# Kernel tuning notes

Hardware: AMD Instinct MI355X
Metric: run time of the kernel (lower is better)

Reference implementation:

```python
"""One inference step of a hybrid diffusion / flow-matching trunk (DEPTH layers, shared weights for two request groups).

Layer pattern: even layers run a bidirectional mLSTM matrix memory (mixer A) and an order-2 bidirectional Hyena
long convolution (mixer B) as parallel head groups behind ONE combined input projection and ONE output projection;
odd layers run 2-D neighbourhood attention over the latent grid (mixer C). Every layer ends with a gated ConvFFN.
Pre-RMSNorm before every sub-layer, adaLN shift/scale/gate from SiLU(c) (latents) or SiLU(c_ctx) (context),
plain residual adds, one final RMSNorm.

Context = un-noised prefix through the same weights: context tokens read only context tokens; latent tokens read
all context tokens (attention: context keys joined into the same softmax; mLSTM: latent scans start from the final
context scan state of the same direction; convolutions: separate sequences).

Inputs:
  x_prompt (BATCH, SEQ, D_MODEL)            context tokens of new requests (group i)
  x_sample (DEC_BATCH, DEC_SEQ, D_MODEL)    noisy latent grid tokens (group ii), row = t // GRID_W, col = t % GRID_W
  state_mlstm_C (DEC_BATCH, N_EVEN, 2, MLSTM_HEADS, MLSTM_HD, MLSTM_HD)  final context matrix memory [fwd, bwd]
  state_mlstm_n (DEC_BATCH, N_EVEN, 2, MLSTM_HEADS, MLSTM_HD)            final context normaliser
  state_mlstm_m (DEC_BATCH, N_EVEN, 2, MLSTM_HEADS)                      final running-max stabiliser
  cache_na_k, cache_na_v (DEC_BATCH, N_ODD, NA_HEADS, PAST_LEN, NA_HD)    context keys / values
  c (DEC_BATCH, D_MODEL) conditioning, c_ctx (D_MODEL,) learned context modulation vector, then weights.
Returns the tuple
  (y_prompt (BATCH, SEQ, D_MODEL), y_sample (DEC_BATCH, DEC_SEQ, D_MODEL),
   new_state_mlstm_C (BATCH, N_EVEN, 2, MLSTM_HEADS, MLSTM_HD, MLSTM_HD),
   new_state_mlstm_n (BATCH, N_EVEN, 2, MLSTM_HEADS, MLSTM_HD),
   new_state_mlstm_m (BATCH, N_EVEN, 2, MLSTM_HEADS),
   new_cache_na_k (BATCH, N_ODD, NA_HEADS, SEQ, NA_HD), new_cache_na_v (BATCH, N_ODD, NA_HEADS, SEQ, NA_HD))
"""
import math
import jax, jax.numpy as jnp
from jax import lax

D_MODEL = 1024
BATCH = 16
SEQ = 256
DEPTH = 2
DEC_BATCH = 4
DEC_SEQ = 2048
PAST_LEN = 512

GRID_W = 64
N_EVEN = (DEPTH + 1) // 2
N_ODD = DEPTH // 2
MLSTM_HEADS = 4
MLSTM_WIDTH = D_MODEL // 2
MLSTM_HD = MLSTM_WIDTH // MLSTM_HEADS
MLSTM_CHUNK = 64
HYENA_WIDTH = D_MODEL // 2
N_BANDS = 16
FILTER_EMB = 2 * N_BANDS + 1
FILTER_HIDDEN = 64
DECAY_FAST = 0.3
DECAY_SLOW = 1.5
DECAY_TARGET = 1e-2
NA_HEADS = 16
NA_HD = D_MODEL // NA_HEADS
NA_KH = 8
NA_KW = 16
Q_BLOCK = 128
FF = 2816
CONV_W = 3
EPS = 1e-6
IN_AB = 4 * MLSTM_WIDTH + 4 * MLSTM_HEADS + 3 * HYENA_WIDTH


F32 = jnp.float32


def rmsnorm(x, g):
    x32 = x.astype(F32)
    y = x32 * lax.rsqrt(jnp.mean(x32 * x32, axis=-1, keepdims=True) + EPS)
    return (y * g.astype(F32)).astype(x.dtype)


def dwconv3(x, w):
    xp = jnp.pad(x, ((0, 0), (1, 1), (0, 0)))
    return xp[:, :-2] * w[0] + xp[:, 1:-1] * w[1] + xp[:, 2:] * w[2]


def adaln(cvec, w, b):
    mod = jax.nn.silu(cvec) @ w + b
    return jnp.split(mod[:, None, :], 6, axis=-1)


def mlstm_chunked(q, k, v, ig, lf, C0, n0, m0):
    B, H, L, d = q.shape
    nc = L // MLSTM_CHUNK

    def to_chunks(t):
        return jnp.moveaxis(t.reshape((B, H, nc, MLSTM_CHUNK) + t.shape[3:]), 2, 0)

    lower = jnp.tril(jnp.ones((MLSTM_CHUNK, MLSTM_CHUNK), dtype=bool))

    def step(carry, xs):
        C, n, m = carry
        qc, kc, vc, ic, fc = xs
        b = jnp.cumsum(fc, axis=-1)
        dmat = jnp.where(lower, b[..., :, None] - b[..., None, :] + ic[..., None, :], -jnp.inf)
        m_inter = b + m[..., None]
        m_t = jnp.maximum(m_inter, jnp.max(dmat, axis=-1))
        s = jnp.exp(dmat - m_t[..., None]) * jnp.einsum('bhtd,bhsd->bhts', qc, kc)
        sc = jnp.exp(m_inter - m_t)
        num = sc[..., None] * jnp.einsum('bhtd,bhde->bhte', qc, C) + jnp.einsum('bhts,bhse->bhte', s, vc)
        den = sc * jnp.einsum('bhtd,bhd->bht', qc, n) + jnp.sum(s, axis=-1)
        hc = num / jnp.maximum(jnp.abs(den), jnp.exp(-m_t))[..., None]
        b_end = b[..., -1]
        to_end = b_end[..., None] - b + ic
        m_new = jnp.maximum(b_end + m, jnp.max(to_end, axis=-1))
        w = jnp.exp(to_end - m_new[..., None])
        decay = jnp.exp(b_end + m - m_new)
        C_new = decay[..., None, None] * C + jnp.einsum('bhs,bhsd,bhse->bhde', w, kc, vc)
        n_new = decay[..., None] * n + jnp.einsum('bhs,bhsd->bhd', w, kc)
        return (C_new, n_new, m_new), hc

    xs = (to_chunks(q), to_chunks(k), to_chunks(v), to_chunks(ig), to_chunks(lf))
    (C, n, m), hs = lax.scan(step, (C0, n0, m0), xs)
    return jnp.moveaxis(hs, 0, 2).reshape(B, H, L, d), (C, n, m)


def mlstm_bidir(q, k, v, gates, state0):
    B, L, _ = q.shape

    def heads(t):
        return t.astype(F32).reshape(B, L, MLSTM_HEADS, MLSTM_HD).transpose(0, 2, 1, 3)

    qh, kh, vh = heads(q), heads(k) * (MLSTM_HD ** -0.5), heads(v)
    g = gates.astype(F32).transpose(0, 2, 1)
    i_f, f_f, i_b, f_b = jnp.split(g, 4, axis=1)
    C0, n0, m0 = state0[0].astype(F32), state0[1].astype(F32), state0[2].astype(F32)
    h_f, (Cf, nf, mf) = mlstm_chunked(qh, kh, vh, i_f, jax.nn.log_sigmoid(f_f), C0[:, 0], n0[:, 0], m0[:, 0])

    def flip(t):
        return jnp.flip(t, axis=2)

    h_b, (Cb, nb, mb) = mlstm_chunked(flip(qh), flip(kh), flip(vh), flip(i_b), flip(jax.nn.log_sigmoid(f_b)),
                                      C0[:, 1], n0[:, 1], m0[:, 1])
    h = h_f + flip(h_b)
    state = (jnp.stack([Cf, Cb], axis=1), jnp.stack([nf, nb], axis=1), jnp.stack([mf, mb], axis=1))
    return h, state


def hyena_filters(L, w1, b1, w2, b2, w3, freq):
    t = jnp.linspace(0.0, 1.0, L, dtype=F32)[:, None]
    wpos = 2.0 * math.pi * jnp.arange(L, dtype=F32)[:, None] / L
    bands = jnp.linspace(1e-4, N_BANDS - 1, N_BANDS, dtype=F32)[None, :]
    z = jnp.concatenate([t, jnp.cos(bands * wpos), -jnp.sin(bands * wpos)], axis=-1)
    fr = freq.astype(F32)
    hdn = jnp.sin(fr * (z @ w1.astype(F32) + b1.astype(F32)))
    hdn = jnp.sin(fr * (hdn @ w2.astype(F32) + b2.astype(F32)))
    filt = hdn @ w3.astype(F32)
    max_decay = math.log(DECAY_TARGET) / DECAY_FAST
    min_decay = math.log(DECAY_TARGET) / DECAY_SLOW
    deltas = jnp.abs(jnp.linspace(min_decay, max_decay, HYENA_WIDTH, dtype=F32))
    decay = jnp.exp(-t * jnp.concatenate([deltas, deltas])[None, :])
    filt = filt * decay
    return filt[:, :HYENA_WIDTH], filt[:, HYENA_WIDTH:]


def long_conv_bidir(u, h_past, h_future):
    B, L, C = u.shape
    two_sided = jnp.concatenate([h_past, jnp.zeros((1, C), F32), h_future[1:][::-1]], axis=0)
    U = jnp.fft.rfft(u, n=2 * L, axis=1)
    K = jnp.fft.rfft(two_sided, axis=0)
    return jnp.fft.irfft(U * K[None], n=2 * L, axis=1)[:, :L]


def mixer_ab(h, state0, w_in, b_gates, w_conv_qk, g_head, w_conv_hy, w_f1, b_f1, w_f2, b_f2, w_f3, freq,
             hy_bias, w_out):
    B, L, _ = h.shape
    MW = MLSTM_WIDTH
    proj = h @ w_in
    qk_raw = proj[..., :2 * MW]
    v_m = proj[..., 2 * MW:3 * MW]
    o_pre = proj[..., 3 * MW:4 * MW]
    gates = proj[..., 4 * MW:4 * MW + 4 * MLSTM_HEADS] + b_gates
    hy = proj[..., 4 * MW + 4 * MLSTM_HEADS:]
    qk = jax.nn.silu(dwconv3(qk_raw, w_conv_qk))
    hm, state = mlstm_bidir(qk[..., :MW], qk[..., MW:], v_m, gates, state0)
    hm = hm * lax.rsqrt(jnp.mean(hm * hm, axis=-1, keepdims=True) + EPS)
    hm = hm.transpose(0, 2, 1, 3).reshape(B, L, MW) * g_head.astype(F32)
    y_m = (hm * jax.nn.sigmoid(o_pre.astype(F32))).astype(h.dtype)
    hy = dwconv3(hy, w_conv_hy)
    v_h, x1, x2 = jnp.split(hy, 3, axis=-1)
    u = (x1 * v_h).astype(F32)
    h_past, h_future = hyena_filters(L, w_f1, b_f1, w_f2, b_f2, w_f3, freq)
    y_h = x2.astype(F32) * (long_conv_bidir(u, h_past, h_future) + hy_bias.astype(F32) * u)
    out = jnp.concatenate([y_m, y_h.astype(h.dtype)], axis=-1) @ w_out
    return out, (state[0].astype(h.dtype), state[1].astype(h.dtype), state[2].astype(h.dtype))


def na_heads(t):
    B, L, _ = t.shape
    return t.reshape(B, L, NA_HEADS, NA_HD).transpose(0, 2, 1, 3)


def dense_attention(q, k, v):
    B, H, L, d = q.shape
    nb = L // Q_BLOCK
    qb = jnp.moveaxis(q.reshape(B, H, nb, Q_BLOCK, d), 2, 0)

    def block(qi):
        s = jnp.einsum('bhqd,bhkd->bhqk', qi, k).astype(F32) * (d ** -0.5)
        p = jax.nn.softmax(s, axis=-1)
        return jnp.einsum('bhqk,bhkd->bhqd', p.astype(v.dtype), v)

    o = lax.map(block, qb)
    return jnp.moveaxis(o, 0, 2).reshape(B, H, L, d)


def mixer_c_context(h, w_in, w_out):
    B, L, _ = h.shape
    q, k, v = jnp.split(h @ w_in, 3, axis=-1)
    q, k, v = na_heads(q), na_heads(k), na_heads(v)
    o = dense_attention(q, k, v)
    return o.transpose(0, 2, 1, 3).reshape(B, L, D_MODEL) @ w_out, k, v


def na_attention(q, k, v, k_ctx, v_ctx, rpb):
    B, H, L, d = q.shape
    R = L // GRID_W
    kh = min(NA_KH, R)
    rows = jnp.arange(R)
    cols = jnp.arange(GRID_W)
    r_start = jnp.clip(rows - kh // 2, 0, R - kh)
    key_rows = r_start[:, None] + jnp.arange(kh)[None, :]
    c_start = jnp.clip(cols - NA_KW // 2, 0, GRID_W - NA_KW)
    col_mask = (cols[None, :] >= c_start[:, None]) & (cols[None, :] < c_start[:, None] + NA_KW)
    qg = q.reshape(B, H, R, GRID_W, d) * (d ** -0.5)
    kg = k.reshape(B, H, R, GRID_W, d)[:, :, key_rows]
    vg = v.reshape(B, H, R, GRID_W, d)[:, :, key_rows]
    s_loc = jnp.einsum('bhrqd,bhrjwd->bhrqjw', qg, kg).astype(F32)
    idx_r = key_rows - rows[:, None] + (NA_KH - 1)
    idx_c = jnp.clip(cols[None, :] - cols[:, None] + (NA_KW - 1), 0, 2 * NA_KW - 2)
    bias = rpb[:, idx_r[:, None, :, None], idx_c[None, :, None, :]]
    s_loc = jnp.where(col_mask[:, None, :], s_loc + bias.astype(F32)[None], -jnp.inf)
    s_ctx = jnp.einsum('bhrqd,bhnd->bhrqn', qg, k_ctx).astype(F32)
    n_loc = kh * GRID_W
    s = jnp.concatenate([s_loc.reshape(B, H, R, GRID_W, n_loc), s_ctx], axis=-1)
    p = jax.nn.softmax(s, axis=-1).astype(v.dtype)
    p_loc = p[..., :n_loc].reshape(B, H, R, GRID_W, kh, GRID_W)
    p_ctx = p[..., n_loc:]
    o = jnp.einsum('bhrqjw,bhrjwd->bhrqd', p_loc, vg) + jnp.einsum('bhrqn,bhnd->bhrqd', p_ctx, v_ctx)
    return o.reshape(B, H, L, d)


def mixer_c_latent(h, k_ctx, v_ctx, w_in, rpb, w_out):
    B, L, _ = h.shape
    q, k, v = jnp.split(h @ w_in, 3, axis=-1)
    o = na_attention(na_heads(q), na_heads(k), na_heads(v), k_ctx, v_ctx, rpb)
    return o.transpose(0, 2, 1, 3).reshape(B, L, D_MODEL) @ w_out


def conv_ffn(h, w_up, w_conv, w_down):
    a, g = jnp.split(h @ w_up, 2, axis=-1)
    return (jax.nn.gelu(dwconv3(a, w_conv)) * g) @ w_down


def setup_inputs(seed: int = 0) -> dict:
    key = jax.random.key(seed)
    ks = jax.random.split(key, 40)

    def nrm(i, shape, scale):
        return jax.random.normal(ks[i], shape, F32) * scale

    D = D_MODEL
    H = MLSTM_HEADS
    gate_noise = nrm(10, (N_EVEN, 4, H), 0.1)
    f_bias = jnp.linspace(3.0, 6.0, H, dtype=F32)[None, :]
    b_gates = jnp.concatenate([gate_noise[:, 0], gate_noise[:, 1] + f_bias,
                               gate_noise[:, 2], gate_noise[:, 3] + f_bias], axis=-1)
    return {
        'x_prompt': nrm(0, (BATCH, SEQ, D), 1.0),
        'x_sample': nrm(1, (DEC_BATCH, DEC_SEQ, D), 1.0),
        'state_mlstm_C': nrm(2, (DEC_BATCH, N_EVEN, 2, H, MLSTM_HD, MLSTM_HD), 0.1),
        'state_mlstm_n': nrm(3, (DEC_BATCH, N_EVEN, 2, H, MLSTM_HD), 0.1),
        'state_mlstm_m': nrm(4, (DEC_BATCH, N_EVEN, 2, H), 0.5),
        'cache_na_k': nrm(5, (DEC_BATCH, N_ODD, NA_HEADS, PAST_LEN, NA_HD), 1.0),
        'cache_na_v': nrm(6, (DEC_BATCH, N_ODD, NA_HEADS, PAST_LEN, NA_HD), 1.0),
        'c': nrm(7, (DEC_BATCH, D), 1.0),
        'c_ctx': nrm(8, (D,), 1.0),
        'w_ada': nrm(9, (DEPTH, D, 6 * D), D ** -0.5),
        'b_ada': nrm(11, (DEPTH, 6 * D), 0.02),
        'g_mix': 1.0 + nrm(12, (DEPTH, D), 0.05),
        'g_ffn': 1.0 + nrm(13, (DEPTH, D), 0.05),
        'g_final': 1.0 + nrm(14, (D,), 0.05),
        'w_in_ab': nrm(15, (N_EVEN, D, IN_AB), D ** -0.5),
        'b_gates': b_gates,
        'w_conv_qk': nrm(16, (N_EVEN, CONV_W, 2 * MLSTM_WIDTH), 0.5),
        'g_mlstm': 1.0 + nrm(17, (N_EVEN, MLSTM_WIDTH), 0.05),
        'w_conv_hy': nrm(18, (N_EVEN, CONV_W, 3 * HYENA_WIDTH), 0.5),
        'w_filt1': nrm(19, (N_EVEN, FILTER_EMB, FILTER_HIDDEN), FILTER_EMB ** -0.5),
        'b_filt1': nrm(20, (N_EVEN, FILTER_HIDDEN), 0.1),
        'w_filt2': nrm(21, (N_EVEN, FILTER_HIDDEN, FILTER_HIDDEN), FILTER_HIDDEN ** -0.5),
        'b_filt2': nrm(22, (N_EVEN, FILTER_HIDDEN), 0.1),
        'w_filt3': nrm(23, (N_EVEN, FILTER_HIDDEN, 2 * HYENA_WIDTH), 0.01),
        'filt_freq': 1.0 + nrm(24, (N_EVEN, FILTER_HIDDEN), 0.1),
        'hyena_bias': nrm(25, (N_EVEN, HYENA_WIDTH), 0.5),
        'w_out_ab': nrm(26, (N_EVEN, D, D), D ** -0.5),
        'w_in_c': nrm(27, (N_ODD, D, 3 * D), D ** -0.5),
        'rpb_c': nrm(28, (N_ODD, NA_HEADS, 2 * NA_KH - 1, 2 * NA_KW - 1), 0.1),
        'w_out_c': nrm(29, (N_ODD, D, D), D ** -0.5),
        'w_up': nrm(30, (DEPTH, D, 2 * FF), D ** -0.5),
        'w_conv_ffn': nrm(31, (DEPTH, CONV_W, FF), 0.5),
        'w_down': nrm(32, (DEPTH, FF, D), FF ** -0.5),
    }


def reference(x_prompt, x_sample, state_mlstm_C, state_mlstm_n, state_mlstm_m, cache_na_k, cache_na_v, c, c_ctx,
              w_ada, b_ada, g_mix, g_ffn, g_final, w_in_ab, b_gates, w_conv_qk, g_mlstm, w_conv_hy,
              w_filt1, b_filt1, w_filt2, b_filt2, w_filt3, filt_freq, hyena_bias, w_out_ab,
              w_in_c, rpb_c, w_out_c, w_up, w_conv_ffn, w_down):
    xp, xs = x_prompt, x_sample
    Bp = xp.shape[0]
    zero_state = (jnp.zeros((Bp, 2, MLSTM_HEADS, MLSTM_HD, MLSTM_HD), xp.dtype),
                  jnp.zeros((Bp, 2, MLSTM_HEADS, MLSTM_HD), xp.dtype),
                  jnp.zeros((Bp, 2, MLSTM_HEADS), xp.dtype))
    new_C, new_n, new_m, new_k, new_v = [], [], [], [], []
    for l in range(DEPTH):
        sh_p1, sc_p1, gt_p1, sh_p2, sc_p2, gt_p2 = adaln(c_ctx[None, :], w_ada[l], b_ada[l])
        sh_s1, sc_s1, gt_s1, sh_s2, sc_s2, gt_s2 = adaln(c, w_ada[l], b_ada[l])
        hp = rmsnorm(xp, g_mix[l]) * (1.0 + sc_p1) + sh_p1
        hs = rmsnorm(xs, g_mix[l]) * (1.0 + sc_s1) + sh_s1
        e = l // 2
        if l % 2 == 0:
            ab = (w_in_ab[e], b_gates[e], w_conv_qk[e], g_mlstm[e], w_conv_hy[e], w_filt1[e], b_filt1[e],
                  w_filt2[e], b_filt2[e], w_filt3[e], filt_freq[e], hyena_bias[e], w_out_ab[e])
            op, (Cp, np_, mp) = mixer_ab(hp, zero_state, *ab)
            os_, _ = mixer_ab(hs, (state_mlstm_C[:, e], state_mlstm_n[:, e], state_mlstm_m[:, e]), *ab)
            new_C.append(Cp)
            new_n.append(np_)
            new_m.append(mp)
        else:
            op, kp, vp = mixer_c_context(hp, w_in_c[e], w_out_c[e])
            os_ = mixer_c_latent(hs, cache_na_k[:, e], cache_na_v[:, e], w_in_c[e], rpb_c[e], w_out_c[e])
            new_k.append(kp)
            new_v.append(vp)
        xp = xp + gt_p1 * op
        xs = xs + gt_s1 * os_
        xp = xp + gt_p2 * conv_ffn(rmsnorm(xp, g_ffn[l]) * (1.0 + sc_p2) + sh_p2, w_up[l], w_conv_ffn[l], w_down[l])
        xs = xs + gt_s2 * conv_ffn(rmsnorm(xs, g_ffn[l]) * (1.0 + sc_s2) + sh_s2, w_up[l], w_conv_ffn[l], w_down[l])
    y_prompt = rmsnorm(xp, g_final)
    y_sample = rmsnorm(xs, g_final)
    new_state_mlstm_C = jnp.stack(new_C, axis=1)
    new_state_mlstm_n = jnp.stack(new_n, axis=1)
    new_state_mlstm_m = jnp.stack(new_m, axis=1)
    new_cache_na_k = jnp.stack(new_k, axis=1)
    new_cache_na_v = jnp.stack(new_v, axis=1)
    return (y_prompt, y_sample, new_state_mlstm_C, new_state_mlstm_n, new_state_mlstm_m, new_cache_na_k, new_cache_na_v)
```

## Files before the change

### kernel.hip

```cpp
#include <hip/hip_runtime.h>
#include <cstdio>
#include <cstdint>
namespace pg8 {
#define PG8_LAS __attribute__((address_space(3)))
typedef unsigned short bf16_t;
typedef short bf16x8 __attribute__((ext_vector_type(8)));
typedef float f32x4 __attribute__((ext_vector_type(4)));
typedef unsigned u32x4 __attribute__((ext_vector_type(4)));
constexpr int BM = 256, BK = 64, HALF = 128, HTB = HALF * BK * 2  , STAGE_BYTES = 8 * HTB, NXCD = 8, WGM = 8;

__host__ __device__ __forceinline__ int lds_byte(int r, int c) { const int st = (r >> 4) * 2 + (c >> 5), rr = r & 15, cc = c & 31, ob = rr * 64 + cc * 2; return st * 1024 + (ob ^ (((ob >> 9) & 1) << 5)); }
__host__ __device__ __forceinline__ void stage_rc(int b, int& R, int& C) { const int st = b / 1024, sb = b % 1024, swz = sb ^ (((sb >> 9) & 1) << 5); R = (st >> 1) * 16 + swz / 64; C = (st & 1) * 32 + (swz % 64) / 2; }
__host__ __device__ __forceinline__ int perm32(int rho) { const int n = rho >> 4, i = rho & 15; return 8 * (i >> 2) + 4 * n + (i & 3); }

struct Unit { int pm, pn; };
struct Gemm { const bf16_t* A; const bf16_t* Bt; int M, N, K; };

struct StaticOrder {
    int nM, nN, nwg, G, c;
    __host__ __device__ void init(int M, int N, int G_, int c_) { nM = M / BM; nN = N / BM; nwg = nM * nN; G = G_; c = c_; }
    __host__ __device__ __forceinline__ bool next(int i, Unit& u) const {
        const long L = (long)i * G + c; if (L >= nwg) return false;
        int wgid = (int)L; { const int q = nwg / NXCD, r = nwg % NXCD, xcd = wgid % NXCD, off = wgid / NXCD; wgid = (xcd < r ? xcd * (q + 1) : r * (q + 1) + (xcd - r) * q) + off; }
        const int nig = WGM * nN, gid = wgid / nig, fm = gid * WGM, gsz = (nM - fm) < WGM ? (nM - fm) : WGM;
        u.pm = fm + ((wgid % nig) % gsz); u.pn = (wgid % nig) / gsz; return true;
    }
    __device__ __forceinline__ void a_ready(const Unit&) const {}
    __device__ __forceinline__ void done(const Unit&) const {}
};

__device__ __forceinline__ unsigned cvt_pk_bf16(float lo, float hi) { unsigned r; asm volatile("v_cvt_pk_bf16_f32 %0, %1, %2" : "=v"(r) : "v"(lo), "v"(hi)); return r; }
typedef float f32x2 __attribute__((ext_vector_type(2)));
__device__ __forceinline__ f32x2 gelu_pk(f32x2 v) {
    const f32x2 av = __builtin_elementwise_abs(v), d = av * 0.2316418882f + 1.0f;
    f32x2 t; t.x = __builtin_amdgcn_rcpf(d.x); t.y = __builtin_amdgcn_rcpf(d.y);
    f32x2 q = t * 0.5307027145f + (-0.7265760135f); q = q * t + 0.7107068705f; q = q * t + (-0.142248368f); q = q * t + 0.127414796f; q = q * t;
    const f32x2 s = (v * v) * (-0.72134752044f);
    f32x2 e; e.x = __builtin_amdgcn_exp2f(s.x); e.y = __builtin_amdgcn_exp2f(s.y);
    const f32x2 m = v * (q * e), r = v - m;
    f32x2 o; o.x = v.x < 0.f ? m.x : r.x; o.y = v.y < 0.f ? m.y : r.y; return o;
}

template <int ACT  > struct EpiBf16 {
    static constexpr bool PERM = true, AFTER_DRAIN = false; static_assert(ACT == 0 || ACT == 1, "EpiBf16: ACT is 0 (none) or 1 (gelu_pk)");
    bf16_t* O; int ldc; const float* bias; int split_cols; size_t split_stride; float scale0;
    __device__ __forceinline__ void operator()(const f32x4 (&acc)[2][2][4][2], const Unit& u, int wr, int wc, int fr, int fq) const {
        const int row0 = u.pm * BM + wr * 64 + fr; int colt = u.pn * BM; bf16_t* base = O;
        float sc = 1.f; if (split_cols) { const int t = colt / split_cols; base += (size_t)t * split_stride; colt -= t * split_cols; if (t == 0) sc = scale0; }
        const int col0 = colt + wc * 32 + 8 * fq, bcol0 = u.pn * BM + wc * 32 + 8 * fq;
        f32x4 bv[2][2];
#pragma unroll
        for (int bj = 0; bj < 2; ++bj)
#pragma unroll
            for (int n = 0; n < 2; ++n) bv[bj][n] = bias ? *(const f32x4*)(bias + bcol0 + bj * HALF + 4 * n) : (f32x4){0.f, 0.f, 0.f, 0.f};
#pragma unroll
        for (int ai = 0; ai < 2; ++ai)
#pragma unroll
            for (int m = 0; m < 4; ++m) { bf16_t* rowp = base + (size_t)(row0 + ai * HALF + m * 16) * ldc + col0;
#pragma unroll
                for (int bj = 0; bj < 2; ++bj) { f32x4 v0 = acc[ai][bj][m][0] + bv[bj][0], v1 = acc[ai][bj][m][1] + bv[bj][1];
                    if (ACT == 1) { f32x2 a = gelu_pk((f32x2){v0[0], v0[1]}), b = gelu_pk((f32x2){v0[2], v0[3]}), c = gelu_pk((f32x2){v1[0], v1[1]}), d = gelu_pk((f32x2){v1[2], v1[3]});
                        v0 = (f32x4){a.x, a.y, b.x, b.y}; v1 = (f32x4){c.x, c.y, d.x, d.y}; }
                    v0 = v0 * sc; v1 = v1 * sc; u32x4 w; w.x = cvt_pk_bf16(v0[0], v0[1]); w.y = cvt_pk_bf16(v0[2], v0[3]); w.z = cvt_pk_bf16(v1[0], v1[1]); w.w = cvt_pk_bf16(v1[2], v1[3]);
                    *(u32x4*)(rowp + bj * HALF) = w; } }
    }
};
typedef float f32x2e __attribute__((ext_vector_type(2)));
typedef __bf16 bf2e __attribute__((ext_vector_type(2)));
__device__ __forceinline__ unsigned pkbf(float lo, float hi) { f32x2e v = {lo, hi}; bf2e b = __builtin_convertvector(v, bf2e); return __builtin_bit_cast(unsigned, b); }
struct EpiProj {
    static constexpr bool PERM = true, AFTER_DRAIN = false;
    bf16_t* O; int ldc; float* gates; int gate_pn;
    __device__ __forceinline__ void operator()(const f32x4 (&acc)[2][2][4][2], const Unit& u, int wr, int wc, int fr, int fq) const {
        const int row0 = u.pm * BM + wr * 64 + fr, col0 = u.pn * BM + wc * 32 + 8 * fq;
        const bool gt = (u.pn == gate_pn) && (wc == 0) && (fq < 2);
#pragma unroll
        for (int ai = 0; ai < 2; ++ai)
#pragma unroll
            for (int m = 0; m < 4; ++m) { const int row = row0 + ai * HALF + m * 16; bf16_t* rowp = O + (size_t)row * ldc + col0;
#pragma unroll
                for (int bj = 0; bj < 2; ++bj) { const f32x4 v0 = acc[ai][bj][m][0], v1 = acc[ai][bj][m][1];
                    u32x4 w; w.x = pkbf(v0[0], v0[1]); w.y = pkbf(v0[2], v0[3]); w.z = pkbf(v1[0], v1[1]); w.w = pkbf(v1[2], v1[3]);
                    *(u32x4*)(rowp + bj * HALF) = w;
                    if (bj == 0 && gt) { *(f32x4*)(gates + (size_t)row * 16 + 8 * fq) = v0; *(f32x4*)(gates + (size_t)row * 16 + 8 * fq + 4) = v1; } } }
    }
};
struct EpiDelta {
    static constexpr bool PERM = true, AFTER_DRAIN = false;
    bf16_t* Dl; const float* gate5;
    __device__ __forceinline__ void operator()(const f32x4 (&acc)[2][2][4][2], const Unit& u, int wr, int wc, int fr, int fq) const {
        const int row0 = u.pm * BM + wr * 64 + fr, col0 = u.pn * BM + wc * 32 + 8 * fq;
        const int v = u.pm < 16 ? 4 : ((u.pm - 16) >> 3);
        const float* g = gate5 + (size_t)v * 6144;
        f32x4 gv[2][2];
#pragma unroll
        for (int bj = 0; bj < 2; ++bj)
#pragma unroll
            for (int n = 0; n < 2; ++n) gv[bj][n] = *(const f32x4*)(g + col0 + bj * HALF + 4 * n);
#pragma unroll
        for (int ai = 0; ai < 2; ++ai)
#pragma unroll
            for (int m = 0; m < 4; ++m) { bf16_t* rowp = Dl + (size_t)(row0 + ai * HALF + m * 16) * 1024 + col0;
#pragma unroll
                for (int bj = 0; bj < 2; ++bj) { const f32x4 v0 = acc[ai][bj][m][0] * gv[bj][0], v1 = acc[ai][bj][m][1] * gv[bj][1];
                    u32x4 w; w.x = pkbf(v0[0], v0[1]); w.y = pkbf(v0[2], v0[3]); w.z = pkbf(v1[0], v1[1]); w.w = pkbf(v1[2], v1[3]);
                    *(u32x4*)(rowp + bj * HALF) = w; } }
    }
};
struct EpiQKV {
    static constexpr bool PERM = true, AFTER_DRAIN = false;
    bf16_t* Q; size_t qkv_stride;
    __device__ __forceinline__ void operator()(const f32x4 (&acc)[2][2][4][2], const Unit& u, int wr, int wc, int fr, int fq) const {
        const int t = u.pn >> 2; const int colt = (u.pn & 3) * BM;
        bf16_t* base = Q + (size_t)t * qkv_stride; const float sc = t == 0 ? 0.18033688011112042f : 1.0f;
        const int row0 = u.pm * BM + wr * 64 + fr, col0 = colt + wc * 32 + 8 * fq;
#pragma unroll
        for (int ai = 0; ai < 2; ++ai)
#pragma unroll
            for (int m = 0; m < 4; ++m) { const int row = row0 + ai * HALF + m * 16; bf16_t* rowp = base + (size_t)row * 1024 + col0;
#pragma unroll
                for (int bj = 0; bj < 2; ++bj) { const f32x4 v0 = acc[ai][bj][m][0] * sc, v1 = acc[ai][bj][m][1] * sc;
                    u32x4 w; w.x = pkbf(v0[0], v0[1]); w.y = pkbf(v0[2], v0[3]); w.z = pkbf(v1[0], v1[1]); w.w = pkbf(v1[2], v1[3]);
                    *(u32x4*)(rowp + bj * HALF) = w; } }
    }
};
template <int CTRL> __device__ __forceinline__ float dpp_mov(float old, float src) {
    return __builtin_bit_cast(float, __builtin_amdgcn_update_dpp(__builtin_bit_cast(int, old), __builtin_bit_cast(int, src), CTRL, 0xF, 0xF, false)); }
struct EpiFfn {
    static constexpr bool PERM = true, AFTER_DRAIN = false;
    bf16_t* act; const float* wconv; float* abnd; float* gbnd; PG8_LAS float* xch;
    __device__ __forceinline__ void operator()(const f32x4 (&acc)[2][2][4][2], const Unit& u, int wr, int wc, int fr, int fq) const {
        constexpr int FFW = 2816;
        const int cl = 32 * wc + 8 * fq, col8 = 128 * u.pn + cl;
        float w0[8], w1[8], w2[8];
        { const f32x4 a0 = *(const f32x4*)(wconv + col8), a1 = *(const f32x4*)(wconv + col8 + 4), b0 = *(const f32x4*)(wconv + FFW + col8), b1 = *(const f32x4*)(wconv + FFW + col8 + 4),
                      c0 = *(const f32x4*)(wconv + 2 * FFW + col8), c1 = *(const f32x4*)(wconv + 2 * FFW + col8 + 4);
#pragma unroll
          for (int i = 0; i < 4; ++i) { w0[i] = a0[i]; w0[4 + i] = a1[i]; w1[i] = b0[i]; w1[4 + i] = b1[i]; w2[i] = c0[i]; w2[4 + i] = c1[i]; } }
#pragma unroll
        for (int ai = 0; ai < 2; ++ai) { const int s = ai * 2 + wr;
            if (fr == 0) { *(PG8_LAS f32x4*)(xch + (s * 2 + 0) * 128 + cl) = acc[ai][0][0][0]; *(PG8_LAS f32x4*)(xch + (s * 2 + 0) * 128 + cl + 4) = acc[ai][0][0][1]; }
            if (fr == 15) { *(PG8_LAS f32x4*)(xch + (s * 2 + 1) * 128 + cl) = acc[ai][0][3][0]; *(PG8_LAS f32x4*)(xch + (s * 2 + 1) * 128 + cl + 4) = acc[ai][0][3][1]; } }
        asm volatile("s_waitcnt lgkmcnt(0)" ::: "memory"); __builtin_amdgcn_s_barrier(); asm volatile("" ::: "memory");
#pragma unroll
        for (int ai = 0; ai < 2; ++ai) { const int s = ai * 2 + wr;
            f32x4 up[2], dn[2];
#pragma unroll
            for (int n = 0; n < 2; ++n) { up[n] = s > 0 ? *(const PG8_LAS f32x4*)(xch + ((s - 1) * 2 + 1) * 128 + cl + 4 * n) : (f32x4){0.f, 0.f, 0.f, 0.f};
                                          dn[n] = s < 3 ? *(const PG8_LAS f32x4*)(xch + ((s + 1) * 2 + 0) * 128 + cl + 4 * n) : (f32x4){0.f, 0.f, 0.f, 0.f}; }
#pragma unroll
            for (int m = 0; m < 4; ++m) { const int row = u.pm * BM + ai * HALF + wr * 64 + m * 16 + fr; float o[8];
#pragma unroll
                for (int n = 0; n < 2; ++n)
#pragma unroll
                    for (int i = 0; i < 4; ++i) { const float cur = acc[ai][0][m][n][i];
                        const float pold = m > 0 ? dpp_mov<0x121>(0.f, acc[ai][0][m > 0 ? m - 1 : 0][n][i]) : up[n][i];
                        const float prev = dpp_mov<0x111>(pold, cur);
                        const float nold = m < 3 ? dpp_mov<0x12F>(0.f, acc[ai][0][m < 3 ? m + 1 : 3][n][i]) : dn[n][i];
                        const float next = dpp_mov<0x101>(nold, cur);
                        const float v = w0[4 * n + i] * prev + w1[4 * n + i] * cur + w2[4 * n + i] * next;
                        const float u2 = v * (-2.3022081981f + -0.1029432396f * v * v);
                        o[4 * n + i] = v * __builtin_amdgcn_rcpf(1.f + __builtin_amdgcn_exp2f(u2)) * acc[ai][1][m][n][i]; }
                const bool edge = (s == 0 && m == 0 && fr == 0) || (s == 3 && m == 3 && fr == 15);
                if (!edge) { u32x4 w; w.x = pkbf(o[0], o[1]); w.y = pkbf(o[2], o[3]); w.z = pkbf(o[4], o[5]); w.w = pkbf(o[6], o[7]); *(u32x4*)(act + (size_t)row * FFW + col8) = w; }
                if (s == 0 && m == 0 && fr < 2) { float* p = abnd + ((size_t)(u.pm * 4 + fr)) * FFW + col8; *(f32x4*)p = acc[ai][0][m][0]; *(f32x4*)(p + 4) = acc[ai][0][m][1];
                    if (fr == 0) { float* q = gbnd + ((size_t)(u.pm * 2 + 0)) * FFW + col8; *(f32x4*)q = acc[ai][1][m][0]; *(f32x4*)(q + 4) = acc[ai][1][m][1]; } }
                if (s == 3 && m == 3 && fr >= 14) { float* p = abnd + ((size_t)(u.pm * 4 + 2 + (fr - 14))) * FFW + col8; *(f32x4*)p = acc[ai][0][m][0]; *(f32x4*)(p + 4) = acc[ai][0][m][1];
                    if (fr == 15) { float* q = gbnd + ((size_t)(u.pm * 2 + 1)) * FFW + col8; *(f32x4*)q = acc[ai][1][m][0]; *(f32x4*)(q + 4) = acc[ai][1][m][1]; } }
            }
        }
    }
};
template <class Epi, class Sched, bool ALIGN_EPI = false, bool SP2 = false>
__device__ __forceinline__ void gemm_phase(PG8_LAS unsigned char* lds, const Gemm g, const Sched& S, const Epi& E) {
    const int tid = threadIdx.x, wid = __builtin_amdgcn_readfirstlane(tid >> 6), lane = tid & 63, wr = wid >> 2, wc = wid & 3, fr = lane & 15, fq = lane >> 4;
    const int K = g.K, nt = K / BK;
    unsigned voffA[2], voffB[2];
#pragma unroll
    for (int i = 0; i < 2; ++i) { int R, C; stage_rc(tid * 16 + i * 8192, R, C); const int Rb = Epi::PERM ? ((R & ~31) + perm32(R & 31)) : R;
        voffA[i] = (unsigned)(R * K + C) * 2u; voffB[i] = (unsigned)(Rb * K + C) * 2u; }
    const size_t kstep = (size_t)(BK * 2);
    const size_t hstep = (size_t)HALF * K * 2;
    const size_t tstep = 2 * hstep;
    const unsigned ldsw = (unsigned)wid * 1024u;
    const int aoff = lds_byte(wr * 64 + fr, fq * 8), boff = lds_byte(wc * 32 + fr, fq * 8);
#define PG8_SA(b, h) (((b) * 2 + (h)) * HTB)
#define PG8_SB(b, h) ((4 + (b) * 2 + (h)) * HTB)
#define PG8_STAGE(bufoff, gbase, voff) do { _Pragma("unroll") for (int _i = 0; _i < 2; ++_i) \
        __builtin_amdgcn_global_load_lds((const unsigned*)((const char*)(gbase) + (voff)[_i]), (PG8_LAS unsigned*)(lds + (bufoff) + ldsw + _i * 8192), 16, 0, 0); } while (0)
#define PG8_LDA(dst, b, h) do { _Pragma("unroll") for (int m = 0; m < 4; ++m) _Pragma("unroll") for (int k = 0; k < 2; ++k) dst[m][k] = *(const PG8_LAS bf16x8*)(lds + PG8_SA(b, h) + aoff + m * 2048 + k * 1024); } while (0)
#define PG8_LDB(dst, b, h) do { _Pragma("unroll") for (int n = 0; n < 2; ++n) _Pragma("unroll") for (int k = 0; k < 2; ++k) dst[n][k] = *(const PG8_LAS bf16x8*)(lds + PG8_SB(b, h) + boff + n * 2048 + k * 1024); } while (0)
#define PG8_MMA(ai, bj, At, Bt) do { __builtin_amdgcn_s_setprio(1); _Pragma("unroll") for (int m = 0; m < 4; ++m) _Pragma("unroll") for (int n = 0; n < 2; ++n) _Pragma("unroll") for (int k = 0; k < 2; ++k) \
        acc[ai][bj][m][n] = __builtin_amdgcn_mfma_f32_16x16x32_bf16(Bt[n][k], At[m][k], acc[ai][bj][m][n], 0, 0, 0); __builtin_amdgcn_s_setprio(0); } while (0)
#define PG8_WAIT_V(n) asm volatile("s_waitcnt vmcnt(" #n ")" ::: "memory")
#define PG8_WAIT_L(n) asm volatile("s_waitcnt lgkmcnt(" #n ")" ::: "memory")
#define PG8_BAR __builtin_amdgcn_s_barrier()
#define PG8_SCHED __builtin_amdgcn_sched_barrier(0)
    Unit cur, nxt; int ui = 0;
    if (!S.next(0, cur)) return;
    f32x4 acc[2][2][4][2];
#pragma unroll
    for (int a = 0; a < 2; ++a)
#pragma unroll
        for (int b = 0; b < 2; ++b)
#pragma unroll
            for (int m = 0; m < 4; ++m)
#pragma unroll
                for (int n = 0; n < 2; ++n) acc[a][b][m][n] = (f32x4){0.f, 0.f, 0.f, 0.f};
    bf16x8 At[4][2], B0[2][2], B1[2][2];
    const char* cA = (const char*)g.A + (size_t)cur.pm * tstep; const char* cB = (const char*)g.Bt + (size_t)cur.pn * tstep;
    S.a_ready(cur);
    if constexpr (SP2) {
        PG8_STAGE(PG8_SB(0, 0), cB, voffB); PG8_STAGE(PG8_SB(0, 1), cB + hstep, voffB); PG8_STAGE(PG8_SA(0, 0), cA, voffA); PG8_STAGE(PG8_SA(0, 1), cA + hstep, voffA);
        if (wr == 1) PG8_BAR;
        PG8_WAIT_V(2); PG8_BAR;
        PG8_STAGE(PG8_SB(1, 0), cB + kstep, voffB); PG8_STAGE(PG8_SA(1, 0), cA + kstep, voffA); PG8_STAGE(PG8_SB(1, 1), cB + hstep + kstep, voffB);
        PG8_WAIT_V(6); PG8_BAR;
    } else {
        PG8_STAGE(PG8_SB(0, 0), cB, voffB); PG8_STAGE(PG8_SA(0, 0), cA, voffA); PG8_STAGE(PG8_SB(0, 1), cB + hstep, voffB); PG8_STAGE(PG8_SA(0, 1), cA + hstep, voffA);
        if (wr == 1) PG8_BAR;
        PG8_WAIT_V(4); PG8_BAR;
        PG8_STAGE(PG8_SB(1, 0), cB + kstep, voffB); PG8_STAGE(PG8_SA(1, 0), cA + kstep, voffA); PG8_STAGE(PG8_SB(1, 1), cB + hstep + kstep, voffB);
        PG8_WAIT_V(6); PG8_BAR;
    }
    for (;;) {
        const bool has_next = S.next(ui + 1, nxt);
        const char* nA = has_next ? (const char*)g.A + (size_t)nxt.pm * tstep : cA; const char* nB = has_next ? (const char*)g.Bt + (size_t)nxt.pn * tstep : cB;
        for (int t = 0; t < nt; t += 2) {
            const bool last = (t == nt - 2);
            const char* a1 = cA + (size_t)(t + 1) * kstep;
            const char* a2 = last ? nA : cA + (size_t)(t + 2) * kstep; const char* b2 = last ? nB : cB + (size_t)(t + 2) * kstep;
            const char* a3 = a2 + kstep; const char* b3 = b2 + kstep;
            if (last && has_next) S.a_ready(nxt);
            if constexpr (SP2) {
            PG8_LDB(B0, 0, 0); PG8_LDB(B1, 0, 1); PG8_SCHED; PG8_LDA(At, 0, 0); PG8_STAGE(PG8_SA(1, 1), a1 + hstep, voffA);
            PG8_WAIT_V(8); PG8_WAIT_L(0); PG8_BAR; PG8_MMA(0, 0, At, B0); PG8_MMA(0, 1, At, B1); PG8_BAR; PG8_SCHED;
            PG8_LDA(At, 0, 1); PG8_STAGE(PG8_SB(0, 0), b2, voffB); PG8_STAGE(PG8_SB(0, 1), b2 + hstep, voffB); PG8_STAGE(PG8_SA(0, 0), a2, voffA);
            PG8_WAIT_V(8); PG8_WAIT_L(0); PG8_BAR; PG8_MMA(1, 0, At, B0); PG8_MMA(1, 1, At, B1); PG8_BAR; PG8_SCHED;
            PG8_LDB(B0, 1, 0); PG8_LDB(B1, 1, 1); PG8_SCHED; PG8_LDA(At, 1, 0); PG8_STAGE(PG8_SA(0, 1), a2 + hstep, voffA);
            PG8_WAIT_V(8); PG8_WAIT_L(0); PG8_BAR; PG8_MMA(0, 0, At, B0); PG8_MMA(0, 1, At, B1); PG8_BAR; PG8_SCHED;
            PG8_LDA(At, 1, 1); PG8_STAGE(PG8_SB(1, 0), b3, voffB); PG8_STAGE(PG8_SB(1, 1), b3 + hstep, voffB); PG8_STAGE(PG8_SA(1, 0), a3, voffA);
            PG8_WAIT_V(8); PG8_WAIT_L(0); PG8_BAR; PG8_MMA(1, 0, At, B0); PG8_MMA(1, 1, At, B1); PG8_BAR; PG8_SCHED;
            } else {
            PG8_LDB(B0, 0, 0); PG8_SCHED; PG8_LDA(At, 0, 0); PG8_STAGE(PG8_SA(1, 1), a1 + hstep, voffA);
            PG8_WAIT_L(8); PG8_BAR; PG8_WAIT_L(0); PG8_MMA(0, 0, At, B0); PG8_BAR; PG8_SCHED;
            PG8_LDB(B1, 0, 1); PG8_STAGE(PG8_SB(0, 0), b2, voffB);
            PG8_BAR; PG8_WAIT_L(0); PG8_MMA(0, 1, At, B1); PG8_BAR;
            PG8_LDA(At, 0, 1); PG8_STAGE(PG8_SA(0, 0), a2, voffA);
            PG8_BAR; PG8_WAIT_L(0); PG8_MMA(1, 0, At, B0); PG8_BAR; PG8_SCHED;
            PG8_STAGE(PG8_SB(0, 1), b2 + hstep, voffB);
            PG8_WAIT_V(6); PG8_BAR; PG8_MMA(1, 1, At, B1); PG8_BAR;
            PG8_LDB(B0, 1, 0); PG8_SCHED; PG8_LDA(At, 1, 0); PG8_STAGE(PG8_SA(0, 1), a2 + hstep, voffA);
            PG8_WAIT_L(8); PG8_BAR; PG8_WAIT_L(0); PG8_MMA(0, 0, At, B0); PG8_BAR; PG8_SCHED;
            PG8_LDB(B1, 1, 1); PG8_STAGE(PG8_SB(1, 0), b3, voffB);
            PG8_BAR; PG8_WAIT_L(0); PG8_MMA(0, 1, At, B1); PG8_BAR;
            PG8_LDA(At, 1, 1); PG8_STAGE(PG8_SA(1, 0), a3, voffA);
            PG8_BAR; PG8_WAIT_L(0); PG8_MMA(1, 0, At, B0); PG8_BAR; PG8_SCHED;
            PG8_STAGE(PG8_SB(1, 1), b3 + hstep, voffB);
            PG8_WAIT_V(6); PG8_BAR; PG8_MMA(1, 1, At, B1); PG8_BAR;
            }
        }
        if constexpr (ALIGN_EPI) { if (wr == 0) PG8_BAR; }
        if constexpr (!Epi::AFTER_DRAIN) { E(acc, cur, wr, wc, fr, fq); S.done(cur); }
        if (!has_next) break;
#pragma unroll
        for (int a = 0; a < 2; ++a)
#pragma unroll
            for (int b = 0; b < 2; ++b)
#pragma unroll
                for (int m = 0; m < 4; ++m)
#pragma unroll
                    for (int n = 0; n < 2; ++n) acc[a][b][m][n] = (f32x4){0.f, 0.f, 0.f, 0.f};
        cur = nxt; cA = nA; cB = nB; ++ui;
        if constexpr (ALIGN_EPI) { if (wr == 1) PG8_BAR; }
    }
    PG8_WAIT_V(0);
    if constexpr (!ALIGN_EPI) { if (wr == 0) PG8_BAR; }
    PG8_BAR;
    if constexpr (Epi::AFTER_DRAIN) { E.fused(acc, cur, wr, wc, fr, fq, lds, wid, lane); S.done(cur); }
#undef PG8_SA
#undef PG8_SB
#undef PG8_STAGE
#undef PG8_LDA
#undef PG8_LDB
#undef PG8_MMA
#undef PG8_WAIT_V
#undef PG8_WAIT_L
#undef PG8_BAR
#undef PG8_SCHED
}
}
#define GAS __attribute__((address_space(1)))
#define LAS __attribute__((address_space(3)))
#define DI __device__ __forceinline__
typedef unsigned short bf16;
typedef float f32x2 __attribute__((ext_vector_type(2)));
typedef float f32x4 __attribute__((ext_vector_type(4)));
typedef float f32x16 __attribute__((ext_vector_type(16)));
typedef short bf16x8 __attribute__((ext_vector_type(8)));
typedef unsigned u32x2 __attribute__((ext_vector_type(2)));
typedef unsigned u32x4 __attribute__((ext_vector_type(4)));
#define MFMA32(a, b, c) __builtin_amdgcn_mfma_f32_32x32x16_bf16((a), (b), (c), 0, 0, 0)

#ifndef MK_ONE_LAUNCH
#define MK_ONE_LAUNCH 1
#endif
namespace mk {
constexpr int NWAVES = 8, NTHR = 512;
constexpr int D = 1024, M = 12288, MPR = 4096;
constexpr int NPROJ = 3840, FF = 2816;
constexpr float EPS = 1e-6f;
constexpr int NPHASES = 18;
constexpr size_t OFF_C = 12582912, OFF_N = 14680064, OFF_MM = 14696448, OFF_K = 14696576, OFF_V = 18890880;
constexpr size_t MiB = 1u << 20;
constexpr size_t WS_CTL = 0, CTL_ZERO_BYTES = 1 * MiB;
constexpr size_t WS_MODP = 105 * MiB;
constexpr size_t WS_MODF = 5 * MiB;
constexpr size_t WS_GATES = 6 * MiB;
constexpr size_t WS_AS = 7 * MiB, WS_MS = 7 * MiB + 512 * 1024, WS_BS = 8 * MiB;
constexpr size_t WS_H2 = 10 * MiB;
constexpr size_t WS_NS = 9 * MiB;
constexpr size_t WS_R2048 = 12 * MiB;
constexpr size_t WS_R256 = 16 * MiB;
constexpr size_t WS_CK = 22 * MiB, WS_CV = 26 * MiB;
constexpr size_t WS_WAB = 30 * MiB, WS_WOAB = 38 * MiB, WS_WC = 40 * MiB, WS_WOC = 46 * MiB, WS_WUP = 48 * MiB, WS_WDN = 70 * MiB;
constexpr size_t WS_H = 81 * MiB;
constexpr size_t WS_BIG = 105 * MiB;
constexpr size_t WS_PROJ = WS_BIG;
constexpr size_t WS_QB = 195 * MiB, WS_KB = 207 * MiB;
constexpr size_t WS_UT = 219 * MiB;
constexpr size_t WS_X2T = 231 * MiB;
constexpr size_t WS_FG = 171 * MiB;
constexpr size_t WS_ABND = 140 * MiB, WS_GBND = 144 * MiB;
constexpr size_t WS_Q1 = WS_BIG, WS_K1 = 129 * MiB, WS_V1 = 153 * MiB;
constexpr size_t WS_DL = WS_BIG;
constexpr size_t WS_END = 256 * MiB;
constexpr int CW_BAR = 4096;
constexpr int RING_BYTES = 131072, LDSCTL_OFF = RING_BYTES, MISC_OFF = LDSCTL_OFF + 320, XCH_OFF = RING_BYTES + 1024, LDS_BYTES = 147456;

DI float bf2f(unsigned short b) { return __uint_as_float((unsigned)b << 16); }
DI unsigned pk2(float lo, float hi) { return pg8::pkbf(lo, hi); }
DI void unpack8(const u32x4 v, float (&f)[8]) {
    f[0] = __uint_as_float(v.x << 16); f[1] = __uint_as_float(v.x & 0xffff0000u); f[2] = __uint_as_float(v.y << 16); f[3] = __uint_as_float(v.y & 0xffff0000u);
    f[4] = __uint_as_float(v.z << 16); f[5] = __uint_as_float(v.z & 0xffff0000u); f[6] = __uint_as_float(v.w << 16); f[7] = __uint_as_float(v.w & 0xffff0000u); }
DI u32x4 pack8(const float (&f)[8]) { u32x4 w; w.x = pk2(f[0], f[1]); w.y = pk2(f[2], f[3]); w.z = pk2(f[4], f[5]); w.w = pk2(f[6], f[7]); return w; }
DI float rcp_f(float x) { return __builtin_amdgcn_rcpf(x); }
DI float exp2_f(float x) { return __builtin_amdgcn_exp2f(x); }
DI float silu_f(float x) { return x * rcp_f(1.f + exp2_f(-1.4426950408889634f * x)); }
DI float sigm_f(float x) { return rcp_f(1.f + exp2_f(-1.4426950408889634f * x)); }
DI float gelu_tanh_f(float x) { const float u2 = x * (-2.3022081986f + -0.1029432396f * x * x); return x * rcp_f(1.f + exp2_f(u2)); }
DI float logsig_f(float x) { return fminf(x, 0.f) - log1pf(__expf(-fabsf(x))); }
DI float wave_sum(float v) {
#pragma unroll
    for (int o = 1; o < 64; o <<= 1) v += __shfl_xor(v, o);
    return v; }
#define LDS_WAIT() asm volatile("s_waitcnt lgkmcnt(0)" ::: "memory")

#define XB_TMO      128
#define XB_XCNT(j)  (256  + 64 * (j))
#define XB_XSUB(j)  (1280 + 64 * (j))
#define XB_XGEN(j)  (2304 + 64 * (j))
#define XB_TOP      3328
#define XB_TOPGEN   3392
#define XCD_BAR_WORDS 3456
#define XB_SPIN_CAP (1u << 20)
DI unsigned xb_ld(unsigned* p)              { return __hip_atomic_load(p, __ATOMIC_RELAXED, __HIP_MEMORY_SCOPE_AGENT); }
DI unsigned xb_add(unsigned* p, unsigned v) { return __hip_atomic_fetch_add(p, v, __ATOMIC_RELAXED, __HIP_MEMORY_SCOPE_AGENT); }
DI unsigned xb_xcc_id() { return (unsigned)__builtin_amdgcn_s_getreg((3 << 11) | 20) & 0xFu; }
#define XB_SPIN(cond, bar) do { unsigned _sp = 0; while (cond) { __builtin_amdgcn_s_sleep(1); \
    if ((++_sp & 255u) == 0u) { if (xb_ld(&(bar)[XB_TMO])) break; if (_sp > XB_SPIN_CAP) { atomicAdd(&(bar)[XB_TMO], 1u); break; } } } } while (0)
struct XcdBarrier { unsigned* bar; unsigned x; volatile LAS unsigned* st; };
DI XcdBarrier xcd_barrier_post(unsigned* bar, volatile LAS unsigned* st) {
    XcdBarrier b; b.bar = bar; b.x = xb_xcc_id(); b.st = st;
    if (threadIdx.x == 0) (void)xb_add(&bar[XB_XCNT(b.x)], 1u);
    return b;
}
DI void xcd_barrier_complete(unsigned* bar, unsigned x, unsigned& nloc, unsigned& nx) {
    const unsigned G = gridDim.x * gridDim.y * gridDim.z;
    unsigned sum, cnt, mine, sp = 0u;
    for (;;) {
        sum = 0u; cnt = 0u; mine = 0u;
#pragma unroll
        for (unsigned j = 0; j < 16; ++j) { const unsigned c = xb_ld(&bar[XB_XCNT(j)]); sum += c; cnt += (c > 0u) ? 1u : 0u; mine = (j == x) ? c : mine; }
        if (sum == G) break;
        __builtin_amdgcn_s_sleep(1);
        if ((++sp & 255u) == 0u) { if (xb_ld(&bar[XB_TMO])) break; if (sp > XB_SPIN_CAP) { atomicAdd(&bar[XB_TMO], 1u); break; } }
    }
    nloc = mine > 0u ? mine : 1u; nx = cnt > 0u ? cnt : 1u;
}
DI void xcd_barrier(const XcdBarrier& b) {
    asm volatile("s_waitcnt vmcnt(0)" ::: "memory");
    __syncthreads();
    if (threadIdx.x == 0) {
        unsigned* bar = b.bar;
        __builtin_amdgcn_s_waitcnt(0);
        unsigned nloc = b.st[0], nx = b.st[1];
        if (nloc == 0u) { xcd_barrier_complete(bar, b.x, nloc, nx); b.st[0] = nloc; b.st[1] = nx; }
        const unsigned old = xb_add(&bar[XB_XSUB(b.x)], 1u);
        const unsigned gen = old / nloc;
        if (old + 1u == (gen + 1u) * nloc) {
            __builtin_amdgcn_fence(__ATOMIC_RELEASE, "agent");
            asm volatile("s_waitcnt vmcnt(0)" ::: "memory");
            const unsigned og = xb_add(&bar[XB_TOP], 1u);
            const unsigned tg = og / nx;
            if (og + 1u == (tg + 1u) * nx) xb_add(&bar[XB_TOPGEN], 1u);
            else XB_SPIN(xb_ld(&bar[XB_TOPGEN]) == tg, bar);
            __builtin_amdgcn_fence(__ATOMIC_ACQUIRE, "agent");
            xb_add(&bar[XB_XGEN(b.x)], 1u);
            asm volatile("s_waitcnt vmcnt(0)" ::: "memory");
        } else {
            XB_SPIN(xb_ld(&bar[XB_XGEN(b.x)]) == gen, bar);
            __builtin_amdgcn_fence(__ATOMIC_ACQUIRE, "agent");
            asm volatile("s_waitcnt vmcnt(0)" ::: "memory");
        }
    }
    __syncthreads();
}

struct Args { const float* in[33]; float* out; unsigned char* ws; int ph_lo, ph_hi; };
enum { I_XP = 0, I_XS, I_STC, I_STN, I_STM, I_CK, I_CV, I_C, I_CCTX, I_WADA, I_BADA, I_GMIX, I_GFFN, I_GFIN, I_WINAB, I_BGATES, I_WCQK, I_GMLSTM, I_WCHY,
       I_WF1, I_BF1, I_WF2, I_BF2, I_WF3, I_FREQ, I_HYB, I_WOUTAB, I_WINC, I_RPB, I_WOUTC, I_WUP, I_WCFFN, I_WDOWN };

DI void row_seq(int row, int& base, int& L) { if (row < MPR) { base = row & ~255; L = 256; } else { base = MPR + ((row - MPR) & ~2047); L = 2048; } }
DI int row_vec(int row) { return row < MPR ? 4 : ((row - MPR) >> 11); }
template <bool FFN_PERM = false> DI void p0_transpose_tile(const float* W, int K, int N, int Npad, bf16* WT, LAS float* T, int item, int tid) {
    const int nblk = Npad / 256, kb = item / nblk, nb = item % nblk, k0 = 64 * kb, n0 = 256 * nb;
    __syncthreads();
    { const int col = n0 + (tid & 63) * 4; const bool ok = col < N; const float* src = W + (size_t)k0 * N + col;
      f32x4 v[8];
#pragma unroll
      for (int i = 0; i < 8; ++i) { const int kk = i * 8 + (tid >> 6); v[i] = ok ? *(const f32x4*)(src + (size_t)kk * N) : (f32x4){0.f, 0.f, 0.f, 0.f}; }
#pragma unroll
      for (int i = 0; i < 8; ++i) { const int kk = i * 8 + (tid >> 6); *(LAS f32x4*)(T + kk * 260 + (tid & 63) * 4) = v[i]; } }
    __syncthreads();
#pragma unroll
    for (int j = 0; j < 4; ++j) { const int n = tid & 255, kg = (tid >> 8) + 2 * j; const LAS float* p = T + (8 * kg) * 260 + n;
        u32x4 o; o.x = pk2(p[0], p[260]); o.y = pk2(p[520], p[780]); o.z = pk2(p[1040], p[1300]); o.w = pk2(p[1560], p[1820]);
        int dr = n0 + n;
        if (FFN_PERM) { const int gsel = dr >= 2816, c = gsel ? dr - 2816 : dr; dr = (c >> 7) * 256 + gsel * 128 + (c & 127); }
        *(u32x4*)(WT + (size_t)dr * K + k0 + 8 * kg) = o; }
}
DI void p0_filter_stage1(const Args& a, int L, int p0, int gcol0, float* H2, LAS float* T, int tid, int lane, int wave) {
    const float* b1 = a.in[I_BF1]; const float* b2 = a.in[I_BF2]; const float* fr = a.in[I_FREQ];
    LAS float* w1s = T; LAS float* w2s = T + 2112; LAS float* hs = T + 2112 + 4096;
    __syncthreads();
    for (int i = tid; i < 2112; i += NTHR) w1s[i] = a.in[I_WF1][i];
    for (int i = tid; i < 4096; i += NTHR) w2s[i] = a.in[I_WF2][i];
    __syncthreads();
    const int p = p0 + lane; const float tpos = (float)p / (float)(L - 1), wrev = (float)p / (float)L;
    float z[33]; z[0] = tpos;
#pragma unroll
    for (int k = 0; k < 16; ++k) { const float band = 1e-4f + (float)k * ((15.0f - 1e-4f) / 15.0f); const float rv = band * wrev; const float ph = 6.283185307179586f * (rv - floorf(rv));
        z[1 + k] = __cosf(ph); z[17 + k] = -__sinf(ph); }
#pragma unroll
    for (int jj = 0; jj < 8; ++jj) { const int j = 8 * wave + jj; float t = b1[j];
#pragma unroll
        for (int i = 0; i < 33; ++i) t += z[i] * w1s[i * 64 + j];
        hs[j * 64 + lane] = sinf(fr[j] * t); }
    __syncthreads();
    float acc[8];
#pragma unroll
    for (int jj = 0; jj < 8; ++jj) acc[jj] = b2[8 * wave + jj];
#pragma unroll 8
    for (int i = 0; i < 64; ++i) { const float hv = hs[i * 64 + lane]; const LAS float* wr = w2s + i * 64 + 8 * wave;
#pragma unroll
        for (int jj = 0; jj < 8; ++jj) acc[jj] += hv * wr[jj]; }
#pragma unroll
    for (int jj = 0; jj < 8; ++jj) { const int j = 8 * wave + jj; H2[(size_t)j * 2304 + gcol0 + lane] = sinf(fr[j] * acc[jj]); }
}
DI void p1_filter_stage2(const Args& a, int L, int p0, int gcol0, int cb, const float* H2, bf16* R, LAS float* w3t, int lane) {
    const float* w3 = a.in[I_WF3];
    const int p = p0 + lane; const float tpos = (float)p / (float)(L - 1);
    float h2[64];
#pragma unroll
    for (int i = 0; i < 64; ++i) h2[i] = H2[(size_t)i * 2304 + gcol0 + lane];
#pragma unroll
    for (int r = 0; r < 16; ++r) { const int i = (lane >> 4) + 4 * r; w3t[(lane & 15) * 64 + i] = w3[i * 1024 + cb * 16 + (lane & 15)]; }
    LDS_WAIT(); asm volatile("" ::: "memory");
    const float mind = -3.0701134573f, maxd = -15.3505672866f;
#pragma unroll 2
    for (int cc = 0; cc < 16; ++cc) { const int c = cb * 16 + cc, c5 = c & 511; float t0 = 0.f, t1 = 0.f, t2 = 0.f, t3 = 0.f;
#pragma unroll
        for (int q = 0; q < 16; ++q) { const f32x4 w = *(const LAS f32x4*)(w3t + cc * 64 + 4 * q); t0 += h2[4 * q] * w[0]; t1 += h2[4 * q + 1] * w[1]; t2 += h2[4 * q + 2] * w[2]; t3 += h2[4 * q + 3] * w[3]; }
        const float delta = fabsf(mind + (float)c5 * ((maxd - mind) / 511.0f)); const float v = ((t0 + t1) + (t2 + t3)) * __expf(-tpos * delta);
        const bf16 vb = (bf16)(pk2(v, 0.f) & 0xffffu);
        if (c < 512) { R[(size_t)c * (2 * L) + (L - p)] = vb; if (p == 0) R[(size_t)c * (2 * L)] = 0; }
        else if (p >= 1) R[(size_t)c5 * (2 * L) + (L + p)] = vb; }
    LDS_WAIT(); asm volatile("" ::: "memory");
}
DI void bg_convert(const Args& a, LAS unsigned char* lds, int set, int widx, int nw, int tid) {
    unsigned char* ws = a.ws; LAS float* T = (LAS float*)lds;
    constexpr int I2 = 16 * 12, I3 = 16 * 4, I4 = 16 * 22, I5 = 44 * 4;
    if (set == 0) { for (int r = widx; r < I4; r += nw) p0_transpose_tile<true>(a.in[I_WUP], 1024, 5632, 5632, (bf16*)(ws + WS_WUP), T, r, tid); }
    else if (set == 1) { for (int r = widx; r < I5; r += nw) p0_transpose_tile(a.in[I_WDOWN], 2816, 1024, 1024, (bf16*)(ws + WS_WDN), T, r, tid); }
    else if (set == 2) { for (int r = widx; r < I2 + I3; r += nw) {
            if (r < I2) p0_transpose_tile(a.in[I_WINC], 1024, 3072, 3072, (bf16*)(ws + WS_WC), T, r, tid);
            else p0_transpose_tile(a.in[I_WOUTC], 1024, 1024, 1024, (bf16*)(ws + WS_WOC), T, r - I2, tid); } }
    else { for (int r = widx; r < I4 + I5; r += nw) {
            if (r < I4) p0_transpose_tile<true>(a.in[I_WUP] + (size_t)1024 * 5632, 1024, 5632, 5632, (bf16*)(ws + WS_WUP) + (size_t)5632 * 1024, T, r, tid);
            else p0_transpose_tile(a.in[I_WDOWN] + (size_t)2816 * 1024, 2816, 1024, 1024, (bf16*)(ws + WS_WDN) + (size_t)1024 * 2816, T, r - I4, tid); } }
    __syncthreads();
}
DI void ph_prologue(const Args& a, LAS unsigned char* lds, int tid, int lane, int wave, int bid, int G) {
    unsigned char* ws = a.ws;
    constexpr int NF1 = 36, NA = 192, I0 = 16 * 15, I1 = 16 * 4, NT = I0 + I1;
    LAS float* T = (LAS float*)lds;
#ifndef MK_P0A
#define MK_P0A 1
#define MK_P0T 1
#define MK_P0F 1
#endif
    for (int rep_ = 0; rep_ < (MK_P0A > MK_P0T ? (MK_P0A > MK_P0F ? MK_P0A : MK_P0F) : (MK_P0T > MK_P0F ? MK_P0T : MK_P0F)); ++rep_)
    for (int it0 = bid; it0 < NF1 + NA + NT; it0 += G) {
        if (it0 < NF1) { if (rep_ < MK_P0F) p0_filter_stage1(a, it0 < 32 ? 2048 : 256, it0 < 32 ? 64 * it0 : 64 * (it0 - 32), 64 * it0, (float*)(ws + WS_H2), T, tid, lane, wave); continue; }
        const int it = it0 - NF1;
        if (it < NA ? rep_ >= MK_P0A : rep_ >= MK_P0T) continue;
        if (it < NA) {
            const int l = it / 96, rem = it % 96, cb = rem >> 5, ks = rem & 31;
            __syncthreads();
            if (tid < 160) { const int v = tid >> 5, k = tid & 31; const float cv = v < 4 ? a.in[I_C][v * 1024 + ks * 32 + k] : a.in[I_CCTX][ks * 32 + k]; T[tid] = silu_f(cv); }
            __syncthreads();
            const int col = cb * 2048 + tid * 4; const float* w = a.in[I_WADA] + ((size_t)(l * 1024 + ks * 32)) * 6144 + col;
            f32x4 a0 = {0.f, 0.f, 0.f, 0.f}, a1 = a0, a2 = a0, a3 = a0, a4 = a0;
#pragma unroll
            for (int kb = 0; kb < 2; ++kb) { f32x4 wv[16];
#pragma unroll
                for (int k = 0; k < 16; ++k) wv[k] = *(const f32x4*)(w + (size_t)(16 * kb + k) * 6144);
#pragma unroll
                for (int k = 0; k < 16; ++k) { const int kk = 16 * kb + k; a0 += wv[k] * T[kk]; a1 += wv[k] * T[32 + kk]; a2 += wv[k] * T[64 + kk]; a3 += wv[k] * T[96 + kk]; a4 += wv[k] * T[128 + kk]; } }
            float* o = (float*)(ws + WS_MODP) + ((size_t)((ks * 2 + l) * 5)) * 6144 + col;
            *(f32x4*)o = a0; *(f32x4*)(o + 6144) = a1; *(f32x4*)(o + 2 * 6144) = a2; *(f32x4*)(o + 3 * 6144) = a3; *(f32x4*)(o + 4 * 6144) = a4;
            continue;
        }
        int r = it - NA;
        if (r < I0) { p0_transpose_tile(a.in[I_WINAB], 1024, 3600, 3840, (bf16*)(ws + WS_WAB), T, r, tid); continue; } r -= I0;
        p0_transpose_tile(a.in[I_WOUTAB], 1024, 1024, 1024, (bf16*)(ws + WS_WOAB), T, r, tid);
    }
    __syncthreads();
    { const int gt = bid * NTHR + tid, NGT = G * NTHR;
      for (int i = gt; i < 2 * 262144; i += NGT) { const int which = i >= 262144, j = which ? i - 262144 : i;
        const float* src = a.in[which ? I_CV : I_CK] + (size_t)j * 8; bf16* dst = (bf16*)(ws + (which ? WS_CV : WS_CK)) + (size_t)j * 8;
        const f32x4 x0 = *(const f32x4*)src, x1 = *(const f32x4*)(src + 4);
        u32x4 o; o.x = pk2(x0[0], x0[1]); o.y = pk2(x0[2], x0[3]); o.z = pk2(x1[0], x1[1]); o.w = pk2(x1[2], x1[3]); *(u32x4*)dst = o; } }
}
DI void ph_modf_norm0(const Args& a, LAS unsigned char* lds, int tid, int lane, int wave, int bid, int G) {
    const float* modP = (const float*)(a.ws + WS_MODP); float* modF = (float*)(a.ws + WS_MODF); const float* bada = a.in[I_BADA];
    for (int i = bid * NTHR + tid; i < 2 * 5 * 6144; i += G * NTHR) { const int l = i / 30720, rem = i % 30720, v = rem / 6144, col = rem % 6144;
        float s = bada[l * 6144 + col];
#pragma unroll 8
        for (int ks = 0; ks < 32; ++ks) s += modP[((size_t)((ks * 2 + l) * 5 + v)) * 6144 + col];
        modF[i] = s; }
    const int rpw = (M + G - 1) / G, r0 = rpw * bid, r1 = (r0 + rpw < M) ? r0 + rpw : M;
    LAS float* shs = (LAS float*)lds;
    for (int v = 0; v < 5; ++v) {
        const bool need = r0 < r1 && (v == 4 ? (r0 < MPR) : (r1 > MPR && ((r0 > MPR ? r0 : MPR) - MPR) >> 11 <= v && v <= ((r1 - 1 - MPR) >> 11)));
        if (!need) continue;
        { const int i = tid; const int ch = i >> 8, c4 = (i & 255) * 4;
            f32x4 s = *(const f32x4*)(bada + ch * 1024 + c4);
#pragma unroll 8
            for (int ks = 0; ks < 32; ++ks) s += *(const f32x4*)(modP + ((size_t)((ks * 2 + 0) * 5 + v)) * 6144 + ch * 1024 + c4);
            *(LAS f32x4*)(shs + (v * 2 + ch) * 1024 + c4) = s; }
    }
    const int NGW = G * NWAVES;
    for (int it = wave * G + bid; it < 2304; it += NGW) { const int pg = it >> 6, cb = it & 63;
        p1_filter_stage2(a, pg < 32 ? 2048 : 256, pg < 32 ? 64 * pg : 64 * (pg - 32), 64 * pg, cb, (const float*)(a.ws + WS_H2), (bf16*)(a.ws + (pg < 32 ? WS_R2048 : WS_R256)), (LAS float*)(lds + 65536 + wave * 4096), lane); }
    __syncthreads();
    { const float* xsB = a.in[I_XS] - (size_t)MPR * D; const float* gvec = a.in[I_GMIX]; bf16* hbuf = (bf16*)(a.ws + WS_H);
        for (int row = r0 + wave; row < r1; row += NWAVES) {
            const float* xr = (row < MPR ? a.in[I_XP] : xsB) + (size_t)row * D; const int slot = row_vec(row);
            f32x4 x[4]; float ss = 0.f;
#pragma unroll
            for (int j = 0; j < 4; ++j) { x[j] = *(const f32x4*)(xr + 4 * lane + 256 * j); ss += (x[j][0] * x[j][0] + x[j][1] * x[j][1]) + (x[j][2] * x[j][2] + x[j][3] * x[j][3]); }
            const float rstd = rsqrtf(wave_sum(ss) * (1.f / D) + EPS);
#pragma unroll
            for (int j = 0; j < 4; ++j) { const int col = 4 * lane + 256 * j; const f32x4 g = *(const f32x4*)(gvec + col), sh = *(const LAS f32x4*)(shs + (slot * 2 + 0) * 1024 + col), sc = *(const LAS f32x4*)(shs + (slot * 2 + 1) * 1024 + col);
                const f32x4 y = x[j] * rstd * g * (sc + 1.f) + sh; u32x2 o; o.x = pk2(y[0], y[1]); o.y = pk2(y[2], y[3]); *(u32x2*)(hbuf + (size_t)row * D + col) = o; }
        }
    }
}
DI void ph_norm(const float* xA, const float* xB, const bf16* delta, float* xout, const float* gvec, const float* mod5  , int chS, int chC, bf16* hbuf, int gw, int NGW, int lane) {
    for (int row0 = gw; row0 < M; row0 += 2 * NGW) {
        f32x4 x[2][4]; u32x2 dq[2][4];
#pragma unroll
        for (int r = 0; r < 2; ++r) { const int row = row0 + r * NGW; if (row < M) { const float* xr = (row < MPR ? xA : xB) + (size_t)row * D;
#pragma unroll
            for (int j = 0; j < 4; ++j) { x[r][j] = *(const f32x4*)(xr + 4 * lane + 256 * j); if (delta) dq[r][j] = *(const u32x2*)(delta + (size_t)row * D + 4 * lane + 256 * j); } } }
#pragma unroll
        for (int r = 0; r < 2; ++r) { const int row = row0 + r * NGW; if (row < M) { const int v = row_vec(row);
            const float* shp = mod5 + (size_t)v * 6144 + chS * 1024; const float* scp = mod5 + (size_t)v * 6144 + chC * 1024; float ss = 0.f;
            if (delta) {
#pragma unroll
                for (int j = 0; j < 4; ++j) { x[r][j][0] += __uint_as_float(dq[r][j].x << 16); x[r][j][1] += __uint_as_float(dq[r][j].x & 0xffff0000u); x[r][j][2] += __uint_as_float(dq[r][j].y << 16); x[r][j][3] += __uint_as_float(dq[r][j].y & 0xffff0000u);
                    *(f32x4*)(xout + (size_t)row * D + 4 * lane + 256 * j) = x[r][j]; } }
#pragma unroll
            for (int j = 0; j < 4; ++j) ss += (x[r][j][0] * x[r][j][0] + x[r][j][1] * x[r][j][1]) + (x[r][j][2] * x[r][j][2] + x[r][j][3] * x[r][j][3]);
            const float rstd = rsqrtf(wave_sum(ss) * (1.f / D) + EPS);
#pragma unroll
            for (int j = 0; j < 4; ++j) { const int col = 4 * lane + 256 * j; const f32x4 g = *(const f32x4*)(gvec + col), sh = *(const f32x4*)(shp + col), sc = *(const f32x4*)(scp + col);
                const f32x4 y = x[r][j] * rstd * g * (sc + 1.f) + sh; u32x2 o; o.x = pk2(y[0], y[1]); o.y = pk2(y[2], y[3]); *(u32x2*)(hbuf + (size_t)row * D + col) = o; } } }
    }
}
DI void ph_final_norm(float* out, const bf16* delta, const float* gvec, int gw, int NGW, int lane) {
    for (int row0 = gw; row0 < M; row0 += 2 * NGW) {
        f32x4 x[2][4]; u32x2 dq[2][4];
#pragma unroll
        for (int r = 0; r < 2; ++r) { const int row = row0 + r * NGW; if (row < M) {
#pragma unroll
            for (int j = 0; j < 4; ++j) { x[r][j] = *(const f32x4*)(out + (size_t)row * D + 4 * lane + 256 * j); dq[r][j] = *(const u32x2*)(delta + (size_t)row * D + 4 * lane + 256 * j); } } }
#pragma unroll
        for (int r = 0; r < 2; ++r) { const int row = row0 + r * NGW; if (row < M) { float ss = 0.f;
#pragma unroll
            for (int j = 0; j < 4; ++j) { x[r][j][0] += __uint_as_float(dq[r][j].x << 16); x[r][j][1] += __uint_as_float(dq[r][j].x & 0xffff0000u); x[r][j][2] += __uint_as_float(dq[r][j].y << 16); x[r][j][3] += __uint_as_float(dq[r][j].y & 0xffff0000u);
                ss += (x[r][j][0] * x[r][j][0] + x[r][j][1] * x[r][j][1]) + (x[r][j][2] * x[r][j][2] + x[r][j][3] * x[r][j][3]); }
            const float rstd = rsqrtf(wave_sum(ss) * (1.f / D) + EPS);
#pragma unroll
            for (int j = 0; j < 4; ++j) { const int col = 4 * lane + 256 * j; const f32x4 g = *(const f32x4*)(gvec + col); *(f32x4*)(out + (size_t)row * D + col) = x[r][j] * rstd * g; } } }
    }
}
DI void conv3_8(const bf16* p0, const bf16* p1, const bf16* p2, bool hp, bool hn, const float* w, int wstride, float (&o)[8]) {
    float c[8], pv[8], nx[8];
    unpack8(*(const u32x4*)p1, c);
    if (hp) unpack8(*(const u32x4*)p0, pv); else {
#pragma unroll
        for (int j = 0; j < 8; ++j) pv[j] = 0.f; }
    if (hn) unpack8(*(const u32x4*)p2, nx); else {
#pragma unroll
        for (int j = 0; j < 8; ++j) nx[j] = 0.f; }
#pragma unroll
    for (int j = 0; j < 8; ++j) o[j] = w[j] * pv[j] + w[wstride + j] * c[j] + w[2 * wstride + j] * nx[j];
}
DI void ph_e1(const Args& a, LAS unsigned char* lds, int tid, int gw, int NGW, int lane, int wave, int bid, int G) {
    unsigned char* ws = a.ws;
    const bf16* proj = (const bf16*)(ws + WS_PROJ); bf16* QB = (bf16*)(ws + WS_QB); bf16* KB = (bf16*)(ws + WS_KB); bf16* UT = (bf16*)(ws + WS_UT); bf16* X2T = (bf16*)(ws + WS_X2T);
    const float* wqk = a.in[I_WCQK]; const float* why = a.in[I_WCHY];
    LAS bf16* Ust = (LAS bf16*)lds; LAS bf16* Xst = (LAS bf16*)(lds + 65536);
    for (int it = bid; it < M / 64; it += G) {
        __syncthreads();
        int sbase, L; row_seq(it * 64, sbase, L);
#pragma unroll 1
        for (int half = 0; half < 2; ++half) {
            const int r0 = it * 64 + 8 * wave + 4 * half;
#define E1_LOAD(rawv, coff_) _Pragma("unroll") for (int j = 0; j < 6; ++j) { const int row = r0 - 1 + j; const bool ok = row >= sbase && row < sbase + L; \
                rawv[j] = ok ? *(const u32x4*)(proj + (size_t)row * NPROJ + (coff_)) : (u32x4){0u, 0u, 0u, 0u}; }
#define E1_CONV(rawv, wp_, wst_, outv) do { float w0_[8], w1_[8], w2_[8]; \
                { const f32x4 a_ = *(const f32x4*)(wp_), b_ = *(const f32x4*)((wp_) + 4), c_ = *(const f32x4*)((wp_) + (wst_)), d_ = *(const f32x4*)((wp_) + (wst_) + 4), e_ = *(const f32x4*)((wp_) + 2 * (wst_)), f_ = *(const f32x4*)((wp_) + 2 * (wst_) + 4); \
                  _Pragma("unroll") for (int j = 0; j < 4; ++j) { w0_[j] = a_[j]; w0_[4 + j] = b_[j]; w1_[j] = c_[j]; w1_[4 + j] = d_[j]; w2_[j] = e_[j]; w2_[4 + j] = f_[j]; } } \
                _Pragma("unroll") for (int o = 0; o < 4; ++o) { float p0[8], p1[8], p2[8]; unpack8(rawv[o], p0); unpack8(rawv[o + 1], p1); unpack8(rawv[o + 2], p2); \
                  _Pragma("unroll") for (int j = 0; j < 8; ++j) outv[o][j] = w0_[j] * p0[j] + w1_[j] * p1[j] + w2_[j] * p2[j]; } } while (0)
            { u32x4 rq[6], rk[6]; E1_LOAD(rq, 8 * lane); E1_LOAD(rk, 512 + 8 * lane);
              float oq[4][8], ok_[4][8]; E1_CONV(rq, wqk + 8 * lane, 1024, oq); E1_CONV(rk, wqk + 512 + 8 * lane, 1024, ok_);
#pragma unroll
              for (int o = 0; o < 4; ++o) {
#pragma unroll
                  for (int j = 0; j < 8; ++j) { oq[o][j] = silu_f(oq[o][j]); ok_[o][j] = silu_f(ok_[o][j]) * 0.08838834764831845f; }
                  *(u32x4*)(QB + (size_t)(r0 + o) * 512 + 8 * lane) = pack8(oq[o]); *(u32x4*)(KB + (size_t)(r0 + o) * 512 + 8 * lane) = pack8(ok_[o]); } }
            { u32x4 rv[6], r1[6], r2[6]; E1_LOAD(rv, 2064 + 8 * lane); E1_LOAD(r1, 2576 + 8 * lane); E1_LOAD(r2, 3088 + 8 * lane);
              float ov[4][8], o1[4][8], o2[4][8]; E1_CONV(rv, why + 8 * lane, 1536, ov); E1_CONV(r1, why + 512 + 8 * lane, 1536, o1); E1_CONV(r2, why + 1024 + 8 * lane, 1536, o2);
#pragma unroll
              for (int o = 0; o < 4; ++o) { const int rl = 8 * wave + 4 * half + o;
#pragma unroll
                  for (int j = 0; j < 8; ++j) ov[o][j] *= o1[o][j];
                  *(LAS u32x4*)(Ust + rl * 512 + 8 * lane) = pack8(ov[o]); *(LAS u32x4*)(Xst + rl * 512 + 8 * lane) = pack8(o2[o]); } }
#undef E1_LOAD
#undef E1_CONV
        }
        __syncthreads();
        for (int idx = tid; idx < 8192; idx += NTHR) { const int c = idx & 511, g = (idx >> 9) & 7, ten = idx >> 12;
            const LAS bf16* src = (ten ? Xst : Ust) + (8 * g) * 512 + c;
            u32x4 o; o.x = (unsigned)src[0] | ((unsigned)src[512] << 16); o.y = (unsigned)src[1024] | ((unsigned)src[1536] << 16);
            o.z = (unsigned)src[2048] | ((unsigned)src[2560] << 16); o.w = (unsigned)src[3072] | ((unsigned)src[3584] << 16);
            *(u32x4*)((ten ? X2T : UT) + (size_t)c * M + it * 64 + 8 * g) = o; }
    }
    const float* gates = (const float*)(ws + WS_GATES); const float* bg = a.in[I_BGATES];
    float* aS = (float*)(ws + WS_AS); float* MSv = (float*)(ws + WS_MS); float* bS = (float*)(ws + WS_BS);
    if (G > M / 64) { if (bid >= M / 64) bg_convert(a, lds, 0, bid - M / 64, G - M / 64, tid); } else bg_convert(a, lds, 0, bid, G, tid);
    const int sw0 = (G > M / 64) ? (bid - M / 64) * NWAVES + wave : gw, sws = (G > M / 64) ? (G - M / 64) * NWAVES : NGW;
    for (int it = sw0; it < 160 && it >= 0; it += sws) {
        const int seq = it >> 3, h = (it >> 1) & 3, dir = it & 1;
        const int L = seq < 16 ? 256 : 2048, base = seq < 16 ? seq * 256 : MPR + (seq - 16) * 2048, per = L / 64;
        const float m0 = seq < 16 ? 0.f : a.in[I_STM][((seq - 16) * 2 + dir) * 4 + h];
        const int gi = dir * 8 + h, gf = dir * 8 + 4 + h; const float bi = bg[gi], bf_ = bg[gf];
        float lf[32], iv[32];
#pragma unroll
        for (int k = 0; k < 32; ++k) if (k < per) { const int p = 64 * k + lane, t = dir ? L - 1 - p : p; const size_t gr = (size_t)(base + t) * 16; lf[k] = gates[gr + gf]; iv[k] = gates[gr + gi]; }
        float cb_ = 0.f, cM = m0;
#pragma unroll
        for (int k = 0; k < 32; ++k) if (k < per) {
            float x = logsig_f(lf[k] + bf_);
#pragma unroll
            for (int o = 1; o < 64; o <<= 1) { const float n = __shfl_up(x, o); if (lane >= o) x += n; }
            const float b = cb_ + x, av = (iv[k] + bi) - b;
            float y = av;
#pragma unroll
            for (int o = 1; o < 64; o <<= 1) { const float n = __shfl_up(y, o); if (lane >= o) y = fmaxf(y, n); }
            const float Mv = fmaxf(cM, y);
            const int p = 64 * k + lane, t = dir ? L - 1 - p : p; const size_t o_ = (size_t)(base + t) * 8 + dir * 4 + h;
            aS[o_] = av; MSv[o_] = Mv; bS[o_] = b;
            cb_ = __shfl(b, 63); cM = __shfl(Mv, 63); }
    }
}
DI void ffn_fix_panel(const Args& a, int layer, int pm, int tid) {
    const float* abnd = (const float*)(a.ws + WS_ABND); const float* gbnd = (const float*)(a.ws + WS_GBND); bf16* act = (bf16*)(a.ws + WS_FG); const float* w = a.in[I_WCFFN] + (size_t)layer * 3 * FF;
    for (int i = tid; i < 2 * FF; i += NTHR) { const int c = i % FF, which = i / FF, row = pm * 256 + (which ? 255 : 0);
        int sbase, L; row_seq(row, sbase, L);
        float prev, cur, next;
        if (which == 0) { cur = abnd[(size_t)(pm * 4 + 0) * FF + c]; next = abnd[(size_t)(pm * 4 + 1) * FF + c]; prev = row > sbase ? abnd[(size_t)((pm - 1) * 4 + 3) * FF + c] : 0.f; }
        else { cur = abnd[(size_t)(pm * 4 + 3) * FF + c]; prev = abnd[(size_t)(pm * 4 + 2) * FF + c]; next = row < sbase + L - 1 ? abnd[(size_t)((pm + 1) * 4 + 0) * FF + c] : 0.f; }
        const float v = w[c] * prev + w[FF + c] * cur + w[2 * FF + c] * next;
        act[(size_t)row * FF + c] = (bf16)(pk2(gelu_tanh_f(v) * gbnd[(size_t)(pm * 2 + which) * FF + c], 0.f) & 0xffffu); }
    asm volatile("s_waitcnt vmcnt(0)" ::: "memory");
    __syncthreads();
}
template <int DK> DI void stage_k_rows(LAS bf16* Kst, const bf16* src, size_t ld, int tid) {
    constexpr int CPR = DK / 8;
#pragma unroll
    for (int c = tid; c < 64 * CPR; c += NTHR) { const int key = c / CPR, ch = c % CPR;
        const u32x4 v = *(const u32x4*)(src + (size_t)key * ld + ch * 8); *(LAS u32x4*)(Kst + key * (DK + 8) + ch * 8) = v; }
}
template <int DV> DI void stage_v_transposed(LAS bf16* Vst, const bf16* src, size_t ld, int tid) {
    constexpr int NCH = DV / 8;
#pragma unroll
    for (int c = tid; c < 64 * NCH; c += NTHR) { const int key = c & 63, ch = c >> 6;
        const u32x4 v = *(const u32x4*)(src + (size_t)key * ld + ch * 8); LAS bf16* d = Vst + (ch * 8) * 72 + key;
        d[0] = (bf16)(v.x & 0xffffu); d[72] = (bf16)(v.x >> 16); d[144] = (bf16)(v.y & 0xffffu); d[216] = (bf16)(v.y >> 16);
        d[288] = (bf16)(v.z & 0xffffu); d[360] = (bf16)(v.z >> 16); d[432] = (bf16)(v.w & 0xffffu); d[504] = (bf16)(v.w >> 16); }
}
DI bf16x8 pack_frag(const f32x16& x, int s) {
    u32x4 p; p.x = pk2(x[8 * s], x[8 * s + 1]); p.y = pk2(x[8 * s + 2], x[8 * s + 3]); p.z = pk2(x[8 * s + 4], x[8 * s + 5]); p.w = pk2(x[8 * s + 6], x[8 * s + 7]);
    return __builtin_bit_cast(bf16x8, p); }
DI bf16x8 ld_vfrag(const LAS bf16* Vst, int e, int s) {
    const u32x2 lo = *(const LAS u32x2*)(Vst + e * 72 + s), hi = *(const LAS u32x2*)(Vst + e * 72 + s + 8);
    u32x4 r; r.x = lo.x; r.y = lo.y; r.z = hi.x; r.w = hi.y; return __builtin_bit_cast(bf16x8, r); }

DI void mlstm_unit(const Args& a, LAS unsigned char* lds, int seq, int h, int qt, int tid, int lane, int wave) {
    unsigned char* ws = a.ws;
    const bf16* QB = (const bf16*)(ws + WS_QB); const bf16* KB = (const bf16*)(ws + WS_KB); const bf16* proj = (const bf16*)(ws + WS_PROJ);
    const float* aS = (const float*)(ws + WS_AS); const float* MSv = (const float*)(ws + WS_MS); const float* bS = (const float*)(ws + WS_BS);
    float* hscr = a.out + OFF_K;
    bf16* ycat = (bf16*)(ws + WS_H);
    const bool isS = seq >= 16; const int L = isS ? 2048 : 256, base = isS ? MPR + (seq - 16) * 2048 : seq * 256, bs = seq - 16;
    LAS bf16* Kst = (LAS bf16*)lds;
    LAS bf16* Vst = (LAS bf16*)(lds + 17408);
    LAS bf16* C0t = (LAS bf16*)lds;
    LAS float* aT = (LAS float*)(lds + 35840);
    LAS float* n0s = (LAS float*)(lds + 36864);
    LAS bf16* Qw = (LAS bf16*)(lds + 37888 + wave * 8704);
    const bf16* GS = (const bf16*)(a.out + OFF_K + (size_t)M * 512);
    const float* NS = (const float*)(ws + WS_NS);
    asm volatile("" : "+v"(lane), "+v"(tid));
    const int lt = lane & 31, hh = lane >> 5, q0 = qt * 256 + 32 * wave, trow = base + q0 + lt;
    { u32x4 qv[8];
#pragma unroll
      for (int i = 0; i < 8; ++i) qv[i] = *(const u32x4*)(QB + (size_t)trow * 512 + h * 128 + 16 * i + 8 * hh);
#pragma unroll
      for (int i = 0; i < 8; ++i) *(LAS u32x4*)(Qw + lt * 136 + 16 * i + 8 * hh) = qv[i]; }
    LDS_WAIT(); asm volatile("" ::: "memory");
#define QF(i) (*(const LAS bf16x8*)(Qw + lt * 136 + 16 * (i) + 8 * hh))
    f32x16 O[4];
#pragma unroll 1
    for (int dir = 0; dir < 2; ++dir) {
#pragma unroll
        for (int eb = 0; eb < 4; ++eb)
#pragma unroll
            for (int r = 0; r < 16; ++r) O[eb][r] = 0.f;
        float den = 0.f;
        const float Mt = MSv[(size_t)trow * 8 + dir * 4 + h], bt = bS[(size_t)trow * 8 + dir * 4 + h];
        if (isS) {
            __syncthreads();
            const int sidx = (bs * 2 + dir) * 4 + h;
            const float m0 = a.in[I_STM][sidx];
            float cf[8]; float Mref = m0;
#pragma unroll
            for (int i = 0; i < 8; ++i) cf[i] = MSv[(size_t)(base + 256 * i + (dir ? 0 : 255)) * 8 + dir * 4 + h];
            if (dir == 0) { if (qt > 0) Mref = cf[0];
#pragma unroll
                for (int i = 1; i < 8; ++i) if (i < qt) Mref = cf[i]; }
            else { if (qt < 7) Mref = cf[7];
#pragma unroll
                for (int i = 6; i >= 0; --i) if (i > qt) Mref = cf[i]; }
            const float c0f = __expf(m0 - Mref);
#pragma unroll
            for (int i = 0; i < 8; ++i) { const bool inc = dir ? (i > qt) : (i < qt); cf[i] = inc ? __expf(cf[i] - Mref) : 0.f; }
            const float* C0 = a.in[I_STC] + (size_t)sidx * 16384; const bf16* Gb = GS + (size_t)sidx * 8 * 16384;
            for (int c = tid; c < 2048; c += NTHR) { const int d = c >> 4, e8 = (c & 15) * 8;
                const f32x4 c0a = *(const f32x4*)(C0 + d * 128 + e8), c0b = *(const f32x4*)(C0 + d * 128 + e8 + 4);
                u32x4 gq[8];
#pragma unroll
                for (int i = 0; i < 8; ++i) gq[i] = *(const u32x4*)(Gb + (size_t)i * 16384 + d * 128 + e8);
                float v[8];
#pragma unroll
                for (int j = 0; j < 4; ++j) { v[j] = c0a[j] * c0f; v[4 + j] = c0b[j] * c0f; }
#pragma unroll
                for (int i = 0; i < 8; ++i) { float g[8]; unpack8(gq[i], g);
#pragma unroll
                    for (int j = 0; j < 8; ++j) v[j] += cf[i] * g[j]; }
                const u32x4 pk = pack8(v);
                C0t[(e8 + 0) * 136 + d] = (bf16)(pk.x & 0xffffu); C0t[(e8 + 1) * 136 + d] = (bf16)(pk.x >> 16); C0t[(e8 + 2) * 136 + d] = (bf16)(pk.y & 0xffffu); C0t[(e8 + 3) * 136 + d] = (bf16)(pk.y >> 16);
                C0t[(e8 + 4) * 136 + d] = (bf16)(pk.z & 0xffffu); C0t[(e8 + 5) * 136 + d] = (bf16)(pk.z >> 16); C0t[(e8 + 6) * 136 + d] = (bf16)(pk.w & 0xffffu); C0t[(e8 + 7) * 136 + d] = (bf16)(pk.w >> 16); }
            if (tid < 128) { float nsv[8];
#pragma unroll
                for (int i = 0; i < 8; ++i) nsv[i] = NS[((size_t)sidx * 8 + i) * 128 + tid];
                float nv = a.in[I_STN][sidx * 128 + tid] * c0f;
#pragma unroll
                for (int i = 0; i < 8; ++i) nv += cf[i] * nsv[i];
                n0s[tid] = nv; }
            __syncthreads();
            const float sc = __expf(Mref - Mt);
            float dq = 0.f;
#pragma unroll
            for (int i = 0; i < 8; ++i) { float q[8]; const u32x4 qq = __builtin_bit_cast(u32x4, QF(i));
                unpack8(qq, q);
#pragma unroll
                for (int j = 0; j < 8; ++j) { dq += q[j] * n0s[16 * i + 8 * hh + j]; q[j] *= sc; }
                const bf16x8 Qs = __builtin_bit_cast(bf16x8, pack8(q));
#pragma unroll
                for (int eb = 0; eb < 4; ++eb) { const bf16x8 cf = *(const LAS bf16x8*)(C0t + (32 * eb + lt) * 136 + 16 * i + 8 * hh); O[eb] = MFMA32(cf, Qs, O[eb]); }
                asm volatile("" ::: "memory"); }
            den += sc * dq;
        }
        const int kt_lo = 4 * qt, kt_hi = 4 * qt + 3;
        u32x4 kreg[2], vreg[2]; float areg = 0.f;
#define ML_LOAD(kt_) do { const int kr0_ = base + 64 * (kt_); _Pragma("unroll") for (int i_ = 0; i_ < 2; ++i_) { const int c_ = tid + NTHR * i_; \
            kreg[i_] = *(const u32x4*)(KB + (size_t)(kr0_ + (c_ >> 4)) * 512 + h * 128 + (c_ & 15) * 8); \
            vreg[i_] = *(const u32x4*)(proj + (size_t)(kr0_ + (c_ & 63)) * NPROJ + 1024 + h * 128 + (c_ >> 6) * 8); } \
            if (tid < 64) areg = aS[(size_t)(kr0_ + tid) * 8 + dir * 4 + h]; } while (0)
        ML_LOAD(kt_lo);
#pragma unroll 1
        for (int kt = kt_lo; kt <= kt_hi; ++kt) {
            __syncthreads();
#pragma unroll
            for (int i_ = 0; i_ < 2; ++i_) { const int c_ = tid + NTHR * i_;
                *(LAS u32x4*)(Kst + (c_ >> 4) * 136 + (c_ & 15) * 8) = kreg[i_];
                LAS bf16* d = Vst + ((c_ >> 6) * 8) * 72 + (c_ & 63); const u32x4 v = vreg[i_];
                d[0] = (bf16)(v.x & 0xffffu); d[72] = (bf16)(v.x >> 16); d[144] = (bf16)(v.y & 0xffffu); d[216] = (bf16)(v.y >> 16);
                d[288] = (bf16)(v.z & 0xffffu); d[360] = (bf16)(v.z >> 16); d[432] = (bf16)(v.w & 0xffffu); d[504] = (bf16)(v.w >> 16); }
            if (tid < 64) aT[tid] = areg;
            if (kt < kt_hi) ML_LOAD(kt + 1);
            __syncthreads();
#pragma unroll 1
            for (int sub = 0; sub < 2; ++sub) {
                const int s0 = 64 * kt + 32 * sub;
                const bool skip = dir ? (s0 + 31 < q0) : (s0 > q0 + 31);
                if (!skip) {
                    f32x16 S;
#pragma unroll
                    for (int r = 0; r < 16; ++r) S[r] = 0.f;
#pragma unroll
                    for (int i = 0; i < 8; ++i) { const bf16x8 kf = *(const LAS bf16x8*)(Kst + (32 * sub + lt) * 136 + 16 * i + 8 * hh); S = MFMA32(kf, QF(i), S); }
                    const bool diag = (s0 == q0);
                    const int vlo = (diag && dir) ? lt : 0, vhi = (diag && !dir) ? lt : 31;
#pragma unroll
                    for (int r = 0; r < 16; ++r) { const int sl = (r & 3) + 8 * (r >> 2) + 4 * hh; const float av = aT[32 * sub + sl];
                        float wgt = __expf(av - Mt);
                        wgt = (sl >= vlo && sl <= vhi) ? wgt : 0.f;
                        const float p = S[r] * wgt; den += p; S[r] = p; }
                    const bf16x8 P0 = pack_frag(S, 0), P1 = pack_frag(S, 1);
#pragma unroll
                    for (int eb = 0; eb < 4; ++eb) {
                        O[eb] = MFMA32(ld_vfrag(Vst, 32 * eb + lt, 32 * sub + 4 * hh), P0, O[eb]);
                        O[eb] = MFMA32(ld_vfrag(Vst, 32 * eb + lt, 32 * sub + 16 + 4 * hh), P1, O[eb]); }
                }
            }
        }
#undef ML_LOAD
        const float dent = den + __shfl_xor(den, 32);
        const float inv = 1.f / fmaxf(fabsf(dent), __expf(-(bt + Mt)));
        int trow2 = trow; asm volatile("" : "+v"(trow2));
        float* hp = hscr + (size_t)trow2 * 512 + h * 128 + 4 * hh;
        if (dir == 0) {
#pragma unroll
            for (int eb = 0; eb < 4; ++eb)
#pragma unroll
                for (int g = 0; g < 4; ++g) { f32x4 v; v[0] = O[eb][4 * g] * inv; v[1] = O[eb][4 * g + 1] * inv; v[2] = O[eb][4 * g + 2] * inv; v[3] = O[eb][4 * g + 3] * inv;
                    *(f32x4*)(hp + 32 * eb + 8 * g) = v; }
        } else {
            float ss = 0.f;
#pragma unroll
            for (int eb = 0; eb < 4; ++eb)
#pragma unroll
                for (int g = 0; g < 4; ++g) { const f32x4 v = *(const f32x4*)(hp + 32 * eb + 8 * g);
#pragma unroll
                    for (int j = 0; j < 4; ++j) { const float x = __builtin_fmaf(O[eb][4 * g + j], inv, v[j]); O[eb][4 * g + j] = x; ss = __builtin_fmaf(x, x, ss); }
                    asm volatile("" ::: "memory"); }
            ss += __shfl_xor(ss, 32);
            const float rs = rsqrtf(ss * (1.f / 128.f) + EPS);
            const float* gh = a.in[I_GMLSTM] + h * 128 + 4 * hh; const bf16* op = proj + (size_t)trow2 * NPROJ + 1536 + h * 128 + 4 * hh; bf16* yp = ycat + (size_t)trow2 * 1024 + h * 128 + 4 * hh;
#pragma unroll
            for (int eb = 0; eb < 4; ++eb)
#pragma unroll
                for (int g = 0; g < 4; ++g) { const int e = 32 * eb + 8 * g; const u32x2 ov = *(const u32x2*)(op + e); const f32x4 gv = *(const f32x4*)(gh + e);
                    const float o0 = __uint_as_float(ov.x << 16), o1 = __uint_as_float(ov.x & 0xffff0000u), o2 = __uint_as_float(ov.y << 16), o3 = __uint_as_float(ov.y & 0xffff0000u);
                    u32x2 w; w.x = pk2(O[eb][4 * g] * rs * gv[0] * sigm_f(o0), O[eb][4 * g + 1] * rs * gv[1] * sigm_f(o1));
                    w.y = pk2(O[eb][4 * g + 2] * rs * gv[2] * sigm_f(o2), O[eb][4 * g + 3] * rs * gv[3] * sigm_f(o3)); *(u32x2*)(yp + e) = w;
                    if (g == 3) asm volatile("" ::: "memory"); }
        }
    }
    __syncthreads();
#undef QF
}
DI void mlstm_state_unit(const Args& a, LAS unsigned char* lds, int seq, int h, int dir, int blk, int tid, int lane, int wave) {
    unsigned char* ws = a.ws;
    const bf16* KB = (const bf16*)(ws + WS_KB); const bf16* proj = (const bf16*)(ws + WS_PROJ);
    const float* aS = (const float*)(ws + WS_AS); const float* MSv = (const float*)(ws + WS_MS); const float* bS = (const float*)(ws + WS_BS);
    asm volatile("" : "+v"(lane), "+v"(tid));
    const bool isS = seq >= 16; const int base = (isS ? MPR + (seq - 16) * 2048 : seq * 256) + 256 * blk, lastrow = base + (dir ? 0 : 255);
    const float ML = MSv[(size_t)lastrow * 8 + dir * 4 + h], bL = bS[(size_t)lastrow * 8 + dir * 4 + h];
    LAS bf16* Kt = (LAS bf16*)lds;
    LAS bf16* Vst = (LAS bf16*)(lds + 18432);
    const int lt = lane & 31, hh = lane >> 5, db = wave >> 1, eb0 = 2 * (wave & 1);
    f32x16 C[2];
#pragma unroll
    for (int j = 0; j < 2; ++j)
#pragma unroll
        for (int r = 0; r < 16; ++r) C[j][r] = 0.f;
    float nacc = 0.f;
    u32x4 kreg[2], vreg[2]; float wreg[2];
#define ST_LOAD(kt_) do { const int kr0_ = base + 64 * (kt_); _Pragma("unroll") for (int i_ = 0; i_ < 2; ++i_) { const int c_ = tid + NTHR * i_, key_ = c_ & 63, ch_ = c_ >> 6; \
        kreg[i_] = *(const u32x4*)(KB + (size_t)(kr0_ + key_) * 512 + h * 128 + ch_ * 8); vreg[i_] = *(const u32x4*)(proj + (size_t)(kr0_ + key_) * NPROJ + 1024 + h * 128 + ch_ * 8); \
        wreg[i_] = aS[(size_t)(kr0_ + key_) * 8 + dir * 4 + h]; } } while (0)
    ST_LOAD(0);
#pragma unroll 1
    for (int kt = 0; kt < 4; ++kt) {
        __syncthreads();
#pragma unroll
        for (int i_ = 0; i_ < 2; ++i_) { const int c_ = tid + NTHR * i_, key = c_ & 63, ch = c_ >> 6; float k[8]; unpack8(kreg[i_], k);
            const float w = __expf(wreg[i_] - ML);
#pragma unroll
            for (int j = 0; j < 8; j += 2) { const unsigned p = pk2(k[j] * w, k[j + 1] * w); Kt[(ch * 8 + j) * 72 + key] = (bf16)(p & 0xffffu); Kt[(ch * 8 + j + 1) * 72 + key] = (bf16)(p >> 16); }
            LAS bf16* d = Vst + (ch * 8) * 72 + key; const u32x4 v = vreg[i_];
            d[0] = (bf16)(v.x & 0xffffu); d[72] = (bf16)(v.x >> 16); d[144] = (bf16)(v.y & 0xffffu); d[216] = (bf16)(v.y >> 16);
            d[288] = (bf16)(v.z & 0xffffu); d[360] = (bf16)(v.z >> 16); d[432] = (bf16)(v.w & 0xffffu); d[504] = (bf16)(v.w >> 16); }
        if (kt < 3) ST_LOAD(kt + 1);
        __syncthreads();
#pragma unroll
        for (int i = 0; i < 4; ++i) { const bf16x8 kf = *(const LAS bf16x8*)(Kt + (32 * db + lt) * 72 + 16 * i + 8 * hh);
#pragma unroll
            for (int j = 0; j < 2; ++j) { const bf16x8 vf = *(const LAS bf16x8*)(Vst + (32 * (eb0 + j) + lt) * 72 + 16 * i + 8 * hh); C[j] = MFMA32(kf, vf, C[j]); } }
        if (tid < 128) { float s = 0.f;
#pragma unroll 8
            for (int k = 0; k < 64; ++k) s += bf2f(Kt[tid * 72 + k]);
            nacc += s; }
    }
#undef ST_LOAD
    if (!isS) {
        float* oc = a.out + OFF_C + ((size_t)((seq * 2 + dir) * 4 + h)) * 16384;
#pragma unroll
        for (int j = 0; j < 2; ++j)
#pragma unroll
            for (int r = 0; r < 16; ++r) { const int d = 32 * db + (r & 3) + 8 * (r >> 2) + 4 * hh, e = 32 * (eb0 + j) + lt; oc[d * 128 + e] = C[j][r]; }
        if (tid < 128) a.out[OFF_N + ((size_t)((seq * 2 + dir) * 4 + h)) * 128 + tid] = nacc;
        if (tid == 0) a.out[OFF_MM + (seq * 2 + dir) * 4 + h] = bL + ML;
    } else {
        const size_t u = ((size_t)(((seq - 16) * 2 + dir) * 4 + h)) * 8 + blk;
        bf16* og = (bf16*)(a.out + OFF_K + (size_t)M * 512) + u * 16384;
#pragma unroll
        for (int j = 0; j < 2; ++j)
#pragma unroll
            for (int r = 0; r < 16; ++r) { const int d = 32 * db + (r & 3) + 8 * (r >> 2) + 4 * hh, e = 32 * (eb0 + j) + lt; og[d * 128 + e] = (bf16)(pk2(C[j][r], 0.f) & 0xffffu); }
        if (tid < 128) ((float*)(ws + WS_NS))[u * 128 + tid] = nacc;
    }
    __syncthreads();
}
constexpr int HY_CP = 8224;
constexpr int HY_UB = 65792, HY_XB = 90624;
DI u32x4 ld16_or0(const bf16* p, bool ok) { u32x4 z = {0u, 0u, 0u, 0u}; return ok ? *(const u32x4*)p : z; }
DI void hy_build_copies(LAS unsigned char* lds, const bf16* R, int RL, int tid) {
    const int nch = RL / 8;
    for (int mch = tid; mch <= nch; mch += NTHR) {
        const u32x4 lo = ld16_or0(R + 8 * (mch - 1), mch >= 1), hi = ld16_or0(R + 8 * mch, mch < nch);
        const unsigned W[8] = {lo.x, lo.y, lo.z, lo.w, hi.x, hi.y, hi.z, hi.w};
#pragma unroll
        for (int sg = 0; sg < 8; ++sg) { u32x4 o;
            if ((sg & 1) == 0) { o.x = W[sg / 2]; o.y = W[sg / 2 + 1]; o.z = W[sg / 2 + 2]; o.w = W[sg / 2 + 3]; }
            else { const int q = (sg - 1) / 2; o.x = __builtin_amdgcn_alignbit(W[q + 1], W[q], 16); o.y = __builtin_amdgcn_alignbit(W[q + 2], W[q + 1], 16);
                   o.z = __builtin_amdgcn_alignbit(W[q + 3], W[q + 2], 16); o.w = __builtin_amdgcn_alignbit(W[q + 4], W[q + 3], 16); }
            *(LAS u32x4*)(lds + sg * HY_CP + 16 * mch) = o; }
    }
}
DI f32x16 hy_mfma_loop(LAS unsigned char* lds, unsigned abase, unsigned bbase, int dlo, int dhi) {
    f32x16 acc;
#pragma unroll
    for (int r = 0; r < 16; ++r) acc[r] = 0.f;
#pragma unroll 2
    for (int dl = dlo; dl <= dhi; ++dl) { const int off = -64 * dl;
        const bf16x8 a0 = *(const LAS bf16x8*)(lds + abase + off), b0 = *(const LAS bf16x8*)(lds + bbase + off);
        const bf16x8 a1 = *(const LAS bf16x8*)(lds + abase + off + 32), b1 = *(const LAS bf16x8*)(lds + bbase + off + 32);
        acc = MFMA32(a0, b0, acc); acc = MFMA32(a1, b1, acc); }
    return acc;
}
DI void hyena_channel(const Args& a, LAS unsigned char* lds, int c, int tid, int lane, int wave) {
    unsigned char* ws = a.ws;
    const bf16* UT = (const bf16*)(ws + WS_UT) + (size_t)c * M; const bf16* X2T = (const bf16*)(ws + WS_X2T) + (size_t)c * M;
    bf16* ycat = (bf16*)(ws + WS_H) + 512 + c; const float hb = a.in[I_HYB][c];
    const int lt = lane & 31, hh = lane >> 5, sg = (8 - (lt & 7)) & 7, i8 = (lt + 7) & ~7;
    LAS bf16* Ub = (LAS bf16*)(lds + HY_UB); LAS bf16* Xb = (LAS bf16*)(lds + HY_XB);
    __syncthreads();
    for (int i = tid; i < 24832 / 16; i += NTHR) *(LAS u32x4*)(lds + HY_UB + 16 * i) = (u32x4){0u, 0u, 0u, 0u};
    hy_build_copies(lds, (const bf16*)(ws + WS_R2048) + (size_t)c * 4096, 4096, tid);
    __syncthreads();
    for (int i = tid; i < 1024; i += NTHR) { const int b = i >> 8, mch = i & 255; const size_t g = (size_t)MPR + b * 2048 + 8 * mch;
        *(LAS u32x4*)(Ub + b * 2568 + 256 + 8 * mch) = *(const u32x4*)(UT + g); *(LAS u32x4*)(Xb + b * 2568 + 256 + 8 * mch) = *(const u32x4*)(X2T + g); }
    __syncthreads();
    { const int bq = lt & 3, Ib = 8 * wave + (lt >> 2);
      const unsigned abase = sg * HY_CP + 2 * (2048 + 8 + 8 * hh - i8), bbase = HY_UB + 2 * (bq * 2568 + 256 + 32 * Ib + 8 * hh);
      const f32x16 acc = hy_mfma_loop(lds, abase, bbase, 8 * wave - 63, 8 * wave + 7);
#pragma unroll
      for (int r = 0; r < 16; ++r) { int t = 32 * Ib + (r & 3) + 8 * (r >> 2) + 4 * hh; asm volatile("" : "+v"(t));
          const float u = bf2f(Ub[bq * 2568 + 256 + t]), x2 = bf2f(Xb[bq * 2568 + 256 + t]);
          const float y = x2 * (acc[r] + hb * u); ycat[(size_t)(MPR + bq * 2048 + t) * 1024] = (bf16)(pk2(y, 0.f) & 0xffffu); } }
    __syncthreads();
    for (int i = tid; i < 24832 / 16; i += NTHR) *(LAS u32x4*)(lds + HY_UB + 16 * i) = (u32x4){0u, 0u, 0u, 0u};
    hy_build_copies(lds, (const bf16*)(ws + WS_R256) + (size_t)c * 512, 512, tid);
    __syncthreads();
    { const int sq = tid >> 5, mch = tid & 31; const size_t g = (size_t)sq * 256 + 8 * mch;
      *(LAS u32x4*)(Ub + sq * 776 + 256 + 8 * mch) = *(const u32x4*)(UT + g); *(LAS u32x4*)(Xb + sq * 776 + 256 + 8 * mch) = *(const u32x4*)(X2T + g); }
    __syncthreads();
    if (wave < 4) { const int bq = 4 * wave + (lt & 3), Ib = lt >> 2;
      const unsigned abase = sg * HY_CP + 2 * (256 + 8 + 8 * hh - i8), bbase = HY_UB + 2 * (bq * 776 + 256 + 32 * Ib + 8 * hh);
      const f32x16 acc = hy_mfma_loop(lds, abase, bbase, -7, 7);
#pragma unroll
      for (int r = 0; r < 16; ++r) { int t = 32 * Ib + (r & 3) + 8 * (r >> 2) + 4 * hh; asm volatile("" : "+v"(t));
          const float u = bf2f(Ub[bq * 776 + 256 + t]), x2 = bf2f(Xb[bq * 776 + 256 + t]);
          const float y = x2 * (acc[r] + hb * u); ycat[(size_t)(bq * 256 + t) * 1024] = (bf16)(pk2(y, 0.f) & 0xffffu); } }
    __syncthreads();
}
#ifndef MK_MB_S
#define MK_MB_S 1
#define MK_MB_P 1
#define MK_MA_H 1
#define MK_MA_S 1
#endif
constexpr int HY_A1 = 256, HY_A2 = 384;
DI void hyena_range(const Args& a, LAS unsigned char* lds, int c_lo, int c_hi, int widx, int nw, int tid, int lane, int wave) {
    const int nch = c_hi - c_lo, nlines = nch / 64;
    if (nch % 64 == 0 && nw % 8 == 0 && nch % nw == 0 && 64 % (8 * nlines) == 0) { const int x = widx & 7, cnt = nch / nw, c0 = c_lo + x * 8 * nlines + (widx >> 3) * cnt;
        for (int c = 0; c < cnt; ++c) hyena_channel(a, lds, c0 + c, tid, lane, wave); }
    else for (int c = c_lo + widx; c < c_hi; c += nw) hyena_channel(a, lds, c, tid, lane, wave);
}
DI void ph_mixers_a(const Args& a, LAS unsigned char* lds, int tid, int lane, int wave, int bid, int G) {
    if (G == 256) { for (int rp = 0; rp < MK_MA_H; ++rp) { hyena_range(a, lds, 0, HY_A1, bid, G, tid, lane, wave); if (bid >= 128) hyena_range(a, lds, HY_A1, HY_A2, bid - 128, 128, tid, lane, wave); } }
    else hyena_range(a, lds, 0, 512, bid, G, tid, lane, wave);
    for (int it = bid; it < 384; it += G) { const bool smp = it < 256; const int rr = smp ? it : it - 256;
        for (int rp = 0; rp < MK_MA_S; ++rp)
        mlstm_state_unit(a, lds, smp ? 16 + (rr >> 6) : (rr >> 3), smp ? (rr >> 4) & 3 : (rr >> 1) & 3, smp ? (rr >> 3) & 1 : rr & 1, smp ? rr & 7 : 0, tid, lane, wave); }
}
DI void ph_mixers_b(const Args& a, LAS unsigned char* lds, int tid, int lane, int wave, int bid, int G) {
    if (G == 256 && bid >= 192) hyena_range(a, lds, HY_A2, 512, bid - 192, 64, tid, lane, wave);
    for (int it = bid; it < 192; it += G) { const bool smp = it < 128; const int rr = smp ? it : it - 128;
        for (int rp = 0; rp < (smp ? MK_MB_S : MK_MB_P); ++rp)
        mlstm_unit(a, lds, smp ? 16 + (rr >> 5) : (rr >> 2), smp ? (rr >> 3) & 3 : rr & 3, smp ? rr & 7 : 0, tid, lane, wave); }
}
DI void attn_unit(const Args& a, LAS unsigned char* lds, int kind, int b, int h, int blk, int tid, int lane, int wave) {
    unsigned char* ws = a.ws;
    const bf16* Q1 = (const bf16*)(ws + WS_Q1); const bf16* K1 = (const bf16*)(ws + WS_K1); const bf16* V1 = (const bf16*)(ws + WS_V1);
    const bf16* CK = (const bf16*)(ws + WS_CK); const bf16* CV = (const bf16*)(ws + WS_CV);
    bf16* obuf = (bf16*)(ws + WS_H);
    LAS bf16* Kst = (LAS bf16*)lds;
    LAS bf16* Vst = (LAS bf16*)(lds + 9216);
    LAS float* rpbs = (LAS float*)(lds + 18432);
    asm volatile("" : "+v"(lane), "+v"(tid));
    const int lt = lane & 31, hh = lane >> 5;
    int qrow, r = 0, qc = 0, nctx, nloc, kr_lo = 0, rs = 0, cs = 0;
    if (kind == 0) { qrow = b * 256 + 32 * wave + lt; nctx = 0; nloc = 4; }
    else { const int r0 = 4 * blk; r = r0 + (wave >> 1); qc = 32 * (wave & 1) + lt; qrow = MPR + b * 2048 + r * 64 + qc; nctx = 8;
        const int lo = r0 - 4 < 0 ? 0 : (r0 - 4 > 24 ? 24 : r0 - 4); const int r3 = r0 + 3 - 4; const int hi = (r3 < 0 ? 0 : (r3 > 24 ? 24 : r3)) + 7;
        kr_lo = lo; nloc = hi - lo + 1; rs = r - 4 < 0 ? 0 : (r - 4 > 24 ? 24 : r - 4); cs = qc - 8 < 0 ? 0 : (qc - 8 > 48 ? 48 : qc - 8);
        __syncthreads();
        if (tid < 465) rpbs[tid] = a.in[I_RPB][h * 465 + tid] * 1.4426950408889634f;
    }
    int icol[2][16]; unsigned okm[2] = {0u, 0u};
#pragma unroll
    for (int sub = 0; sub < 2; ++sub)
#pragma unroll
        for (int q = 0; q < 16; ++q) { const int kc = 32 * sub + (q & 3) + 8 * (q >> 2) + 4 * hh; int ic = kc - qc + 15; ic = ic < 0 ? 0 : (ic > 30 ? 30 : ic);
            icol[sub][q] = ic; okm[sub] |= ((kc >= cs) && (kc < cs + 16)) ? (1u << q) : 0u; }
    bf16x8 Qf[4];
#pragma unroll
    for (int i = 0; i < 4; ++i) Qf[i] = *(const bf16x8*)(Q1 + (size_t)qrow * 1024 + h * 64 + 16 * i + 8 * hh);
    f32x16 O[2];
#pragma unroll
    for (int eb = 0; eb < 2; ++eb)
#pragma unroll
        for (int q = 0; q < 16; ++q) O[eb][q] = 0.f;
    float mrun = -INFINITY, lrun = 0.f;
    const int kkey = tid >> 3, kch = tid & 7, vkey = tid & 63, vch = tid >> 6;
    u32x4 kreg, vreg;
#define ATT_SRC(st_, ksrc_, vsrc_, ld_) do { const bool ic_ = (st_) < nctx; const int kr_ = kr_lo + ((st_) - nctx); \
        if (ic_) { ksrc_ = CK + ((size_t)((b * 16 + h) * 512 + 64 * (st_))) * 64; vsrc_ = CV + ((size_t)((b * 16 + h) * 512 + 64 * (st_))) * 64; ld_ = 64; } \
        else if (kind == 0) { const size_t row0 = (size_t)b * 256 + 64 * (st_); ksrc_ = K1 + row0 * 1024 + h * 64; vsrc_ = V1 + row0 * 1024 + h * 64; ld_ = 1024; } \
        else { const size_t row0 = (size_t)MPR + b * 2048 + kr_ * 64; ksrc_ = K1 + row0 * 1024 + h * 64; vsrc_ = V1 + row0 * 1024 + h * 64; ld_ = 1024; } } while (0)
    { const bf16* ksrc; const bf16* vsrc; size_t ld; ATT_SRC(0, ksrc, vsrc, ld);
      kreg = *(const u32x4*)(ksrc + (size_t)kkey * ld + kch * 8); vreg = *(const u32x4*)(vsrc + (size_t)vkey * ld + vch * 8); }
#pragma unroll 1
    for (int st = 0; st < nctx + nloc; ++st) {
        const bool isctx = st < nctx; const int kr = kr_lo + (st - nctx);
        __syncthreads();
        *(LAS u32x4*)(Kst + kkey * 72 + kch * 8) = kreg;
        { LAS bf16* d = Vst + (vch * 8) * 72 + vkey;
          d[0] = (bf16)(vreg.x & 0xffffu); d[72] = (bf16)(vreg.x >> 16); d[144] = (bf16)(vreg.y & 0xffffu); d[216] = (bf16)(vreg.y >> 16);
          d[288] = (bf16)(vreg.z & 0xffffu); d[360] = (bf16)(vreg.z >> 16); d[432] = (bf16)(vreg.w & 0xffffu); d[504] = (bf16)(vreg.w >> 16); }
        if (st + 1 < nctx + nloc) { const bf16* ksrc; const bf16* vsrc; size_t ld; ATT_SRC(st + 1, ksrc, vsrc, ld);
            kreg = *(const u32x4*)(ksrc + (size_t)kkey * ld + kch * 8); vreg = *(const u32x4*)(vsrc + (size_t)vkey * ld + vch * 8); }
        __syncthreads();
        const bool active = (kind == 0) || isctx || (kr >= rs && kr < rs + 8);
        if (active) {
#pragma unroll
            for (int sub = 0; sub < 2; ++sub) {
                f32x16 S;
#pragma unroll
                for (int q = 0; q < 16; ++q) S[q] = 0.f;
#pragma unroll
                for (int i = 0; i < 4; ++i) { const bf16x8 kf = *(const LAS bf16x8*)(Kst + (32 * sub + lt) * 72 + 16 * i + 8 * hh); S = MFMA32(kf, Qf[i], S); }
                if (kind == 1 && !isctx) {
                    const LAS float* rb = rpbs + (kr - r + 7) * 31;
                    float bv[16];
#pragma unroll
                    for (int q = 0; q < 16; ++q) bv[q] = rb[icol[sub][q]];
#pragma unroll
                    for (int q = 0; q < 16; ++q) S[q] = ((okm[sub] >> q) & 1u) ? S[q] + bv[q] : -INFINITY;
                }
                float mx = fmaxf(fmaxf(fmaxf(S[0], S[1]), fmaxf(S[2], S[3])), fmaxf(fmaxf(S[4], S[5]), fmaxf(S[6], S[7])));
                mx = fmaxf(mx, fmaxf(fmaxf(fmaxf(S[8], S[9]), fmaxf(S[10], S[11])), fmaxf(fmaxf(S[12], S[13]), fmaxf(S[14], S[15]))));
                { const auto sw_ = __builtin_amdgcn_permlane32_swap(__float_as_uint(mx), __float_as_uint(mx), false, false); mx = fmaxf(__uint_as_float(sw_[0]), __uint_as_float(sw_[1])); }
                if (!__all(mx <= mrun + 8.f)) { const float mnew = fmaxf(mrun, mx); const float alpha = exp2_f(mrun - mnew);
                    lrun *= alpha; mrun = mnew;
#pragma unroll
                    for (int eb = 0; eb < 2; ++eb)
#pragma unroll
                        for (int q = 0; q < 16; ++q) O[eb][q] *= alpha; }
                float ps = 0.f;
#pragma unroll
                for (int q = 0; q < 16; ++q) { const float p = exp2_f(S[q] - mrun); S[q] = p; ps += p; }
                lrun += ps;
                const bf16x8 P0 = pack_frag(S, 0), P1 = pack_frag(S, 1);
#pragma unroll
                for (int eb = 0; eb < 2; ++eb) {
                    O[eb] = MFMA32(ld_vfrag(Vst, 32 * eb + lt, 32 * sub + 4 * hh), P0, O[eb]);
                    O[eb] = MFMA32(ld_vfrag(Vst, 32 * eb + lt, 32 * sub + 16 + 4 * hh), P1, O[eb]); }
            }
        }
    }
    const float inv = 1.f / (lrun + __shfl_xor(lrun, 32));
    bf16* op = obuf + (size_t)qrow * 1024 + h * 64;
#pragma unroll
    for (int eb = 0; eb < 2; ++eb)
#pragma unroll
        for (int g = 0; g < 4; ++g) { u32x2 w; w.x = pk2(O[eb][4 * g] * inv, O[eb][4 * g + 1] * inv); w.y = pk2(O[eb][4 * g + 2] * inv, O[eb][4 * g + 3] * inv);
            *(u32x2*)(op + 32 * eb + 8 * g + 4 * hh) = w; }
    __syncthreads();
#undef ATT_SRC
}
#ifndef MK_AT_N
#define MK_AT_N 1
#define MK_AT_C 1
#endif
DI void ph_attention(const Args& a, LAS unsigned char* lds, int tid, int lane, int wave, int bid, int G) {
    for (int it = bid; it < 768; it += G) {
        if (it < 512) { for (int rp = 0; rp < MK_AT_N; ++rp) attn_unit(a, lds, 1, it >> 7, (it >> 3) & 15, it & 7, tid, lane, wave); }
        else { const int r = it - 512; for (int rp = 0; rp < MK_AT_C; ++rp) attn_unit(a, lds, 0, r >> 4, r & 15, 0, tid, lane, wave); }
    }
}
DI void cache_out(const Args& a, int widx, int nw, int tid) {
    const bf16* K1 = (const bf16*)(a.ws + WS_K1); const bf16* V1 = (const bf16*)(a.ws + WS_V1);
    for (int i = widx * NTHR + tid; i < 2 * MPR * 128; i += nw * NTHR) { const int ten = i >= MPR * 128, j = ten ? i - MPR * 128 : i, row = j >> 7, c8 = (j & 127) * 8;
        float f[8]; unpack8(*(const u32x4*)((ten ? V1 : K1) + (size_t)row * 1024 + c8), f);
        const int hh = c8 >> 6, d = c8 & 63, b = row >> 8, tt = row & 255;
        float* p = a.out + (ten ? OFF_V : OFF_K) + ((size_t)((b * 16 + hh) * 256 + tt)) * 64 + d;
        *(f32x4*)p = (f32x4){f[0], f[1], f[2], f[3]}; *(f32x4*)(p + 4) = (f32x4){f[4], f[5], f[6], f[7]}; }
}
__global__ void __launch_bounds__(NTHR, 2) mk_fwd(Args a) {
    extern __shared__ __attribute__((aligned(16))) unsigned char lds_raw[];
    LAS unsigned char* lds = (LAS unsigned char*)lds_raw;
    const int tid = threadIdx.x, lane = tid & 63, wave = __builtin_amdgcn_readfirstlane(tid >> 6), bid = blockIdx.x, G = gridDim.x;
    const int gw = bid * NWAVES + wave, NGW = G * NWAVES;
    unsigned char* ws = a.ws;
    for (int u = tid; u < (LDS_BYTES - LDSCTL_OFF) / 4; u += NTHR) ((LAS unsigned*)(lds + LDSCTL_OFF))[u] = 0u;
    __syncthreads();
    XcdBarrier bar; bar.bar = (unsigned*)(ws + WS_CTL) + CW_BAR; bar.x = 0; bar.st = nullptr;
    const bool multi = (a.ph_hi - a.ph_lo) > 1;
    if (multi) bar = xcd_barrier_post((unsigned*)(ws + WS_CTL) + CW_BAR, (volatile LAS unsigned*)(lds + MISC_OFF) + 8);
    float* out = a.out;
    float* modF = (float*)(ws + WS_MODF);
    bf16* hbuf = (bf16*)(ws + WS_H);
    bf16* dlt = (bf16*)(ws + WS_DL);
    const float* xsB = a.in[I_XS] - (size_t)MPR * D;
    const int lo = a.ph_lo, hi = a.ph_hi;
#ifndef MK_ONLY
#define MK_ONLY -1
#endif
#define IN(k) ((MK_ONLY < 0 || MK_ONLY == (k)) && lo <= (k) && (k) < hi)
#define SEAM(k) do { if ((k) + 1 < hi) xcd_barrier(bar); } while (0)
#ifndef MK_REPMASK
#define MK_REPMASK 0u
#endif
#define MK_REP(k) (((MK_REPMASK >> (k)) & 1u) ? 2 : 1)
#define PH(k, ...) if (IN(k)) { if (MK_REP(k) == 2) { __VA_ARGS__ xcd_barrier(bar); } { __VA_ARGS__ } SEAM(k); }
#define GEMM_UP(l) do { pg8::Gemm g{hbuf, (const bf16*)(ws + WS_WUP) + (size_t)(l) * 5632 * 1024, M, 2 * FF, D}; pg8::StaticOrder S; S.init(M, 2 * FF, G, bid); \
            pg8::EpiFfn E{(bf16*)(ws + WS_FG), a.in[I_WCFFN] + (size_t)(l) * 3 * FF, (float*)(ws + WS_ABND), (float*)(ws + WS_GBND), (LAS float*)(lds + XCH_OFF)}; \
            pg8::gemm_phase<pg8::EpiFfn, pg8::StaticOrder, true, true>(lds, g, S, E); } while (0)
#define GEMM_DOWN(l) do { pg8::Gemm g{(const bf16*)(ws + WS_FG), (const bf16*)(ws + WS_WDN) + (size_t)(l) * 1024 * FF, M, D, FF}; pg8::StaticOrder S; S.init(M, D, G, bid); \
            { pg8::Unit u_; for (int i_ = 0; S.next(i_, u_); ++i_) ffn_fix_panel(a, (l), u_.pm, tid); }     \
            pg8::EpiDelta E{dlt, modF + (size_t)(l) * 5 * 6144 + 5 * 1024}; \
            pg8::gemm_phase<pg8::EpiDelta, pg8::StaticOrder, true, true>(lds, g, S, E); } while (0)
    PH(0, ph_prologue(a, lds, tid, lane, wave, bid, G);)
    PH(1, ph_modf_norm0(a, lds, tid, lane, wave, bid, G);)
    PH(2, pg8::Gemm g{hbuf, (const bf16*)(ws + WS_WAB), M, NPROJ, D}; pg8::StaticOrder S; S.init(M, NPROJ, G, bid);
            pg8::EpiProj E{(bf16*)(ws + WS_PROJ), NPROJ, (float*)(ws + WS_GATES), 8};
            pg8::gemm_phase<pg8::EpiProj, pg8::StaticOrder, true, true>(lds, g, S, E);)
    PH(3, ph_e1(a, lds, tid, gw, NGW, lane, wave, bid, G);)
    PH(4, ph_mixers_a(a, lds, tid, lane, wave, bid, G);)
    PH(5, ph_mixers_b(a, lds, tid, lane, wave, bid, G);)
    PH(6, pg8::Gemm g{hbuf, (const bf16*)(ws + WS_WOAB), M, D, D}; pg8::StaticOrder S; S.init(M, D, G, bid);
            pg8::EpiDelta E{dlt, modF + 2 * 1024};
            pg8::gemm_phase<pg8::EpiDelta, pg8::StaticOrder, true, true>(lds, g, S, E);
            { const int busy = (M / 256) * (D / 256); if (G > busy) { if (bid >= busy) bg_convert(a, lds, 1, bid - busy, G - busy, tid); } else bg_convert(a, lds, 1, bid, G, tid); })
    PH(7, ph_norm(a.in[I_XP], xsB, dlt, out, a.in[I_GFFN], modF, 3, 4, hbuf, gw, NGW, lane);)
    PH(8, GEMM_UP(0);)
    PH(9, GEMM_DOWN(0); { const int busy = (M / 256) * (D / 256); if (G > busy) { if (bid >= busy) bg_convert(a, lds, 2, bid - busy, G - busy, tid); } else bg_convert(a, lds, 2, bid, G, tid); })
    PH(10, ph_norm(out, out, dlt, out, a.in[I_GMIX] + D, modF + 5 * 6144, 0, 1, hbuf, gw, NGW, lane);)
    PH(11, pg8::Gemm g{hbuf, (const bf16*)(ws + WS_WC), M, 3 * D, D}; pg8::StaticOrder S; S.init(M, 3 * D, G, bid);
            pg8::EpiQKV E{(bf16*)(ws + WS_Q1), (size_t)(WS_K1 - WS_Q1) / 2};
            pg8::gemm_phase<pg8::EpiQKV, pg8::StaticOrder, true, true>(lds, g, S, E);
            { const int nt_ = (M / 256) * (3 * D / 256), full = nt_ % G; if (full > 0 && full < G) { if (bid >= full) bg_convert(a, lds, 3, bid - full, G - full, tid); } else bg_convert(a, lds, 3, bid, G, tid); })
    PH(12, ph_attention(a, lds, tid, lane, wave, bid, G);)
    PH(13, pg8::Gemm g{hbuf, (const bf16*)(ws + WS_WOC), M, D, D}; pg8::StaticOrder S; S.init(M, D, G, bid);
            pg8::EpiDelta E{dlt, modF + 5 * 6144 + 2 * 1024};
            pg8::gemm_phase<pg8::EpiDelta, pg8::StaticOrder, true, true>(lds, g, S, E);
            { const int busy = (M / 256) * (D / 256); if (G > busy) { if (bid >= busy) cache_out(a, bid - busy, G - busy, tid); } else cache_out(a, bid, G, tid); })
    PH(14, ph_norm(out, out, dlt, out, a.in[I_GFFN] + D, modF + 5 * 6144, 3, 4, hbuf, gw, NGW, lane);)
    PH(15, GEMM_UP(1);)
    PH(16, GEMM_DOWN(1);)
    PH(17, ph_final_norm(out, dlt, a.in[I_GFIN], gw, NGW, lane);)
#undef IN
#undef SEAM
}
}

extern "C" void kernel_launch(void* const* d_in, const int* in_sizes, int n_in, void* d_out, int out_size, void* d_ws, size_t ws_size, hipStream_t stream) {
    using namespace mk;
    static int grid = 0;
    if (grid == 0) {
        if (n_in != 33 || out_size != 23085184 || ws_size < WS_END) { fprintf(stderr, "kernel_launch: unexpected shapes: n_in %d out %d ws %zu\n", n_in, out_size, ws_size); grid = -1; return; }
        int dev = 0, cus = 0, per_cu = 0;
        if (hipGetDevice(&dev) != hipSuccess || hipDeviceGetAttribute(&cus, hipDeviceAttributeMultiprocessorCount, dev) != hipSuccess) { grid = -1; return; }
        if (hipFuncSetAttribute((const void*)mk_fwd, hipFuncAttributeMaxDynamicSharedMemorySize, LDS_BYTES) != hipSuccess) { fprintf(stderr, "kernel_launch: hipFuncSetAttribute failed\n"); grid = -1; return; }
        if (hipOccupancyMaxActiveBlocksPerMultiprocessor(&per_cu, (const void*)mk_fwd, NTHR, LDS_BYTES) != hipSuccess || per_cu < 1) { fprintf(stderr, "kernel_launch: occupancy query says %d\n", per_cu); per_cu = 1; }
        (void)hipGetLastError();
        grid = cus;
    }
    if (grid < 0) return;
    if (hipMemsetAsync((char*)d_ws + WS_CTL, 0, CTL_ZERO_BYTES, stream) != hipSuccess) return;
    Args a{};
    for (int i = 0; i < 33; ++i) a.in[i] = (const float*)d_in[i];
    a.out = (float*)d_out; a.ws = (unsigned char*)d_ws;
#if MK_ONE_LAUNCH
    a.ph_lo = 0; a.ph_hi = NPHASES;
    { void* args[] = {&a};
      hipError_t e = hipLaunchCooperativeKernel((const void*)mk_fwd, dim3(grid), dim3(NTHR), args, LDS_BYTES, stream);
      if (e != hipSuccess) fprintf(stderr, "kernel_launch: cooperative launch failed: %s (grid %d)\n", hipGetErrorString(e), grid); }
#else
    for (int ph = 0; ph < NPHASES; ++ph) { a.ph_lo = ph; a.ph_hi = ph + 1; hipLaunchKernelGGL(mk_fwd, dim3(grid), dim3(NTHR), LDS_BYTES, stream, a); }
#endif
}
```

Baseline: 1.194 ms.

## Fuse short convs into projection epilogue and emit Hyena inputs transposed via GEMM

Splits the combined input projection into two GEMMs. The Q/K/V/gate part fuses the depthwise 3-tap conv and SiLU into its epilogue, using DPP row shifts and an LDS halo exchange, and stores tile-boundary rows for a small fix-up pass. The Hyena part is computed as a transposed GEMM so its outputs land column-major, and the Hyena short conv is applied on the fly when the mixer loads its sequences. This removes the separate e1 pass that re-read the projection buffer, ran the convs and transposed through LDS. In exchange it adds epilogue complexity, extra barriers, and a boundary-patch step.

Measured after the change: 1.168 ms. -2.2%, faster.

```diff
diff --git a/kernel.hip b/kernel.hip
--- a/kernel.hip
+++ b/kernel.hip
@@ -68,21 +68,73 @@
 typedef float f32x2e __attribute__((ext_vector_type(2)));
 typedef __bf16 bf2e __attribute__((ext_vector_type(2)));
 __device__ __forceinline__ unsigned pkbf(float lo, float hi) { f32x2e v = {lo, hi}; bf2e b = __builtin_convertvector(v, bf2e); return __builtin_bit_cast(unsigned, b); }
-struct EpiProj {
+template <int CTRL> __device__ __forceinline__ float dpp_mov(float old, float src) {
+    return __builtin_bit_cast(float, __builtin_amdgcn_update_dpp(__builtin_bit_cast(int, old), __builtin_bit_cast(int, src), CTRL, 0xF, 0xF, false)); }
+struct EpiInAB {
     static constexpr bool PERM = true, AFTER_DRAIN = false;
-    bf16_t* O; int ldc; float* gates; int gate_pn;
+    bf16_t* QK; bf16_t* VO; float* gates; const float* wconv; float* qkbnd; PG8_LAS float* xch;
     __device__ __forceinline__ void operator()(const f32x4 (&acc)[2][2][4][2], const Unit& u, int wr, int wc, int fr, int fq) const {
-        const int row0 = u.pm * BM + wr * 64 + fr, col0 = u.pn * BM + wc * 32 + 8 * fq;
-        const bool gt = (u.pn == gate_pn) && (wc == 0) && (fq < 2);
-#pragma unroll
-        for (int ai = 0; ai < 2; ++ai)
-#pragma unroll
-            for (int m = 0; m < 4; ++m) { const int row = row0 + ai * HALF + m * 16; bf16_t* rowp = O + (size_t)row * ldc + col0;
-#pragma unroll
-                for (int bj = 0; bj < 2; ++bj) { const f32x4 v0 = acc[ai][bj][m][0], v1 = acc[ai][bj][m][1];
-                    u32x4 w; w.x = pkbf(v0[0], v0[1]); w.y = pkbf(v0[2], v0[3]); w.z = pkbf(v1[0], v1[1]); w.w = pkbf(v1[2], v1[3]);
-                    *(u32x4*)(rowp + bj * HALF) = w;
-                    if (bj == 0 && gt) { *(f32x4*)(gates + (size_t)row * 16 + 8 * fq) = v0; *(f32x4*)(gates + (size_t)row * 16 + 8 * fq + 4) = v1; } } }
+        const int row0 = u.pm * BM + wr * 64 + fr;
+        if (u.pn >= 4) {
+            if (u.pn < 8) { const int col0 = (u.pn - 4) * BM + wc * 32 + 8 * fq;
+#pragma unroll
+                for (int ai = 0; ai < 2; ++ai)
+#pragma unroll
+                    for (int m = 0; m < 4; ++m) { bf16_t* rowp = VO + (size_t)(row0 + ai * HALF + m * 16) * 1024 + col0;
+#pragma unroll
+                        for (int bj = 0; bj < 2; ++bj) { const f32x4 v0 = acc[ai][bj][m][0], v1 = acc[ai][bj][m][1];
+                            u32x4 w; w.x = pkbf(v0[0], v0[1]); w.y = pkbf(v0[2], v0[3]); w.z = pkbf(v1[0], v1[1]); w.w = pkbf(v1[2], v1[3]); *(u32x4*)(rowp + bj * HALF) = w; } }
+            } else if (wc == 0 && fq < 2) {
+#pragma unroll
+                for (int ai = 0; ai < 2; ++ai)
+#pragma unroll
+                    for (int m = 0; m < 4; ++m) { float* g = gates + (size_t)(row0 + ai * HALF + m * 16) * 16 + 8 * fq; *(f32x4*)g = acc[ai][0][m][0]; *(f32x4*)(g + 4) = acc[ai][0][m][1]; }
+            }
+            asm volatile("s_waitcnt lgkmcnt(0)" ::: "memory"); __builtin_amdgcn_s_barrier(); asm volatile("" ::: "memory");
+            return;
+        }
+        const int cl = 32 * wc + 8 * fq;
+        const int isk = u.pn >> 1; const float osc = isk ? 0.08838834764831845f : 1.0f;
+        bf16_t* obase = QK + (size_t)isk * ((size_t)12288 * 512) + (u.pn & 1) * BM;
+#pragma unroll
+        for (int ai = 0; ai < 2; ++ai) { const int s = ai * 2 + wr;
+#pragma unroll
+            for (int bj = 0; bj < 2; ++bj) {
+                if (fr == 0) { *(PG8_LAS f32x4*)(xch + (s * 2 + 0) * 256 + bj * HALF + cl) = acc[ai][bj][0][0]; *(PG8_LAS f32x4*)(xch + (s * 2 + 0) * 256 + bj * HALF + cl + 4) = acc[ai][bj][0][1]; }
+                if (fr == 15) { *(PG8_LAS f32x4*)(xch + (s * 2 + 1) * 256 + bj * HALF + cl) = acc[ai][bj][3][0]; *(PG8_LAS f32x4*)(xch + (s * 2 + 1) * 256 + bj * HALF + cl + 4) = acc[ai][bj][3][1]; } } }
+        asm volatile("s_waitcnt lgkmcnt(0)" ::: "memory"); __builtin_amdgcn_s_barrier(); asm volatile("" ::: "memory");
+#pragma unroll
+        for (int bj = 0; bj < 2; ++bj) { const int colw = u.pn * BM + bj * HALF + cl;
+            float w0[8], w1[8], w2[8];
+            { const f32x4 a0 = *(const f32x4*)(wconv + colw), a1 = *(const f32x4*)(wconv + colw + 4), b0 = *(const f32x4*)(wconv + 1024 + colw), b1 = *(const f32x4*)(wconv + 1024 + colw + 4),
+                          c0 = *(const f32x4*)(wconv + 2048 + colw), c1 = *(const f32x4*)(wconv + 2048 + colw + 4);
+#pragma unroll
+              for (int i = 0; i < 4; ++i) { w0[i] = a0[i]; w0[4 + i] = a1[i]; w1[i] = b0[i]; w1[4 + i] = b1[i]; w2[i] = c0[i]; w2[4 + i] = c1[i]; } }
+#pragma unroll
+            for (int ai = 0; ai < 2; ++ai) { const int s = ai * 2 + wr;
+                f32x4 up[2], dn[2];
+#pragma unroll
+                for (int n = 0; n < 2; ++n) { up[n] = s > 0 ? *(const PG8_LAS f32x4*)(xch + ((s - 1) * 2 + 1) * 256 + bj * HALF + cl + 4 * n) : (f32x4){0.f, 0.f, 0.f, 0.f};
+                                              dn[n] = s < 3 ? *(const PG8_LAS f32x4*)(xch + ((s + 1) * 2 + 0) * 256 + bj * HALF + cl + 4 * n) : (f32x4){0.f, 0.f, 0.f, 0.f}; }
+#pragma unroll
+                for (int m = 0; m < 4; ++m) { const int row = row0 + ai * HALF + m * 16; float o[8];
+#pragma unroll
+                    for (int n = 0; n < 2; ++n)
+#pragma unroll
+                        for (int i = 0; i < 4; ++i) { const float cur = acc[ai][bj][m][n][i];
+                            const float pold = m > 0 ? dpp_mov<0x121>(0.f, acc[ai][bj][m > 0 ? m - 1 : 0][n][i]) : up[n][i];
+                            const float prev = dpp_mov<0x111>(pold, cur);
+                            const float nold = m < 3 ? dpp_mov<0x12F>(0.f, acc[ai][bj][m < 3 ? m + 1 : 3][n][i]) : dn[n][i];
+                            const float next = dpp_mov<0x101>(nold, cur);
+                            const float v = w0[4 * n + i] * prev + w1[4 * n + i] * cur + w2[4 * n + i] * next;
+                            o[4 * n + i] = v * __builtin_amdgcn_rcpf(1.f + __builtin_amdgcn_exp2f(-1.4426950408889634f * v)) * osc; }
+                    const bool edge = (s == 0 && m == 0 && fr == 0) || (s == 3 && m == 3 && fr == 15);
+                    if (!edge) { u32x4 w; w.x = pkbf(o[0], o[1]); w.y = pkbf(o[2], o[3]); w.z = pkbf(o[4], o[5]); w.w = pkbf(o[6], o[7]); *(u32x4*)(obase + (size_t)row * 512 + bj * HALF + cl) = w; }
+                    if (s == 0 && m == 0 && fr < 2) { float* p = qkbnd + ((size_t)(u.pm * 4 + fr)) * 1024 + colw; *(f32x4*)p = acc[ai][bj][m][0]; *(f32x4*)(p + 4) = acc[ai][bj][m][1]; }
+                    if (s == 3 && m == 3 && fr >= 14) { float* p = qkbnd + ((size_t)(u.pm * 4 + 2 + (fr - 14))) * 1024 + colw; *(f32x4*)p = acc[ai][bj][m][0]; *(f32x4*)(p + 4) = acc[ai][bj][m][1]; }
+                }
+            }
+        }
     }
 };
 struct EpiDelta {
@@ -124,8 +176,6 @@
                     *(u32x4*)(rowp + bj * HALF) = w; } }
     }
 };
-template <int CTRL> __device__ __forceinline__ float dpp_mov(float old, float src) {
-    return __builtin_bit_cast(float, __builtin_amdgcn_update_dpp(__builtin_bit_cast(int, old), __builtin_bit_cast(int, src), CTRL, 0xF, 0xF, false)); }
 struct EpiFfn {
     static constexpr bool PERM = true, AFTER_DRAIN = false;
     bf16_t* act; const float* wconv; float* abnd; float* gbnd; PG8_LAS float* xch;
@@ -308,7 +358,7 @@
 namespace mk {
 constexpr int NWAVES = 8, NTHR = 512;
 constexpr int D = 1024, M = 12288, MPR = 4096;
-constexpr int NPROJ = 3840, FF = 2816;
+constexpr int NPROJ = 2304, FF = 2816;
 constexpr float EPS = 1e-6f;
 constexpr int NPHASES = 18;
 constexpr size_t OFF_C = 12582912, OFF_N = 14680064, OFF_MM = 14696448, OFF_K = 14696576, OFF_V = 18890880;
@@ -323,13 +373,13 @@
 constexpr size_t WS_R2048 = 12 * MiB;
 constexpr size_t WS_R256 = 16 * MiB;
 constexpr size_t WS_CK = 22 * MiB, WS_CV = 26 * MiB;
-constexpr size_t WS_WAB = 30 * MiB, WS_WOAB = 38 * MiB, WS_WC = 40 * MiB, WS_WOC = 46 * MiB, WS_WUP = 48 * MiB, WS_WDN = 70 * MiB;
+constexpr size_t WS_WAB = 30 * MiB, WS_WHY = 35 * MiB, WS_WOAB = 38 * MiB, WS_WC = 40 * MiB, WS_WOC = 46 * MiB, WS_WUP = 48 * MiB, WS_WDN = 70 * MiB;
 constexpr size_t WS_H = 81 * MiB;
 constexpr size_t WS_BIG = 105 * MiB;
-constexpr size_t WS_PROJ = WS_BIG;
+constexpr size_t WS_VO = WS_BIG;
+constexpr size_t WS_HYT = 129 * MiB;
+constexpr size_t WS_QKBND = 166 * MiB;
 constexpr size_t WS_QB = 195 * MiB, WS_KB = 207 * MiB;
-constexpr size_t WS_UT = 219 * MiB;
-constexpr size_t WS_X2T = 231 * MiB;
 constexpr size_t WS_FG = 171 * MiB;
 constexpr size_t WS_ABND = 140 * MiB, WS_GBND = 144 * MiB;
 constexpr size_t WS_Q1 = WS_BIG, WS_K1 = 129 * MiB, WS_V1 = 153 * MiB;
@@ -423,13 +473,14 @@
 
 DI void row_seq(int row, int& base, int& L) { if (row < MPR) { base = row & ~255; L = 256; } else { base = MPR + ((row - MPR) & ~2047); L = 2048; } }
 DI int row_vec(int row) { return row < MPR ? 4 : ((row - MPR) >> 11); }
-template <bool FFN_PERM = false> DI void p0_transpose_tile(const float* W, int K, int N, int Npad, bf16* WT, LAS float* T, int item, int tid) {
+template <bool FFN_PERM = false> DI void p0_transpose_tile(const float* W, int K, int N, int Npad, bf16* WT, LAS float* T, int item, int tid, int ldw = 0) {
+    if (ldw == 0) ldw = N;
     const int nblk = Npad / 256, kb = item / nblk, nb = item % nblk, k0 = 64 * kb, n0 = 256 * nb;
     __syncthreads();
-    { const int col = n0 + (tid & 63) * 4; const bool ok = col < N; const float* src = W + (size_t)k0 * N + col;
+    { const int col = n0 + (tid & 63) * 4; const bool ok = col < N; const float* src = W + (size_t)k0 * ldw + col;
       f32x4 v[8];
 #pragma unroll
-      for (int i = 0; i < 8; ++i) { const int kk = i * 8 + (tid >> 6); v[i] = ok ? *(const f32x4*)(src + (size_t)kk * N) : (f32x4){0.f, 0.f, 0.f, 0.f}; }
+      for (int i = 0; i < 8; ++i) { const int kk = i * 8 + (tid >> 6); v[i] = ok ? *(const f32x4*)(src + (size_t)kk * ldw) : (f32x4){0.f, 0.f, 0.f, 0.f}; }
 #pragma unroll
       for (int i = 0; i < 8; ++i) { const int kk = i * 8 + (tid >> 6); *(LAS f32x4*)(T + kk * 260 + (tid & 63) * 4) = v[i]; } }
     __syncthreads();
@@ -503,7 +554,7 @@
 }
 DI void ph_prologue(const Args& a, LAS unsigned char* lds, int tid, int lane, int wave, int bid, int G) {
     unsigned char* ws = a.ws;
-    constexpr int NF1 = 36, NA = 192, I0 = 16 * 15, I1 = 16 * 4, NT = I0 + I1;
+    constexpr int NF1 = 36, NA = 192, I0 = 16 * 9, IH = 16 * 6, I1 = 16 * 4, NT = I0 + IH + I1;
     LAS float* T = (LAS float*)lds;
 #ifndef MK_P0A
 #define MK_P0A 1
@@ -533,7 +584,8 @@
             continue;
         }
         int r = it - NA;
-        if (r < I0) { p0_transpose_tile(a.in[I_WINAB], 1024, 3600, 3840, (bf16*)(ws + WS_WAB), T, r, tid); continue; } r -= I0;
+        if (r < I0) { p0_transpose_tile(a.in[I_WINAB], 1024, 2064, 2304, (bf16*)(ws + WS_WAB), T, r, tid, 3600); continue; } r -= I0;
+        if (r < IH) { p0_transpose_tile(a.in[I_WINAB] + 2064, 1024, 1536, 1536, (bf16*)(ws + WS_WHY), T, r, tid, 3600); continue; } r -= IH;
         p0_transpose_tile(a.in[I_WOUTAB], 1024, 1024, 1024, (bf16*)(ws + WS_WOAB), T, r, tid);
     }
     __syncthreads();
@@ -617,65 +669,20 @@
             for (int j = 0; j < 4; ++j) { const int col = 4 * lane + 256 * j; const f32x4 g = *(const f32x4*)(gvec + col); *(f32x4*)(out + (size_t)row * D + col) = x[r][j] * rstd * g; } } }
     }
 }
-DI void conv3_8(const bf16* p0, const bf16* p1, const bf16* p2, bool hp, bool hn, const float* w, int wstride, float (&o)[8]) {
-    float c[8], pv[8], nx[8];
-    unpack8(*(const u32x4*)p1, c);
-    if (hp) unpack8(*(const u32x4*)p0, pv); else {
-#pragma unroll
-        for (int j = 0; j < 8; ++j) pv[j] = 0.f; }
-    if (hn) unpack8(*(const u32x4*)p2, nx); else {
-#pragma unroll
-        for (int j = 0; j < 8; ++j) nx[j] = 0.f; }
-#pragma unroll
-    for (int j = 0; j < 8; ++j) o[j] = w[j] * pv[j] + w[wstride + j] * c[j] + w[2 * wstride + j] * nx[j];
-}
 DI void ph_e1(const Args& a, LAS unsigned char* lds, int tid, int gw, int NGW, int lane, int wave, int bid, int G) {
     unsigned char* ws = a.ws;
-    const bf16* proj = (const bf16*)(ws + WS_PROJ); bf16* QB = (bf16*)(ws + WS_QB); bf16* KB = (bf16*)(ws + WS_KB); bf16* UT = (bf16*)(ws + WS_UT); bf16* X2T = (bf16*)(ws + WS_X2T);
-    const float* wqk = a.in[I_WCQK]; const float* why = a.in[I_WCHY];
-    LAS bf16* Ust = (LAS bf16*)lds; LAS bf16* Xst = (LAS bf16*)(lds + 65536);
-    for (int it = bid; it < M / 64; it += G) {
-        __syncthreads();
-        int sbase, L; row_seq(it * 64, sbase, L);
-#pragma unroll 1
-        for (int half = 0; half < 2; ++half) {
-            const int r0 = it * 64 + 8 * wave + 4 * half;
-#define E1_LOAD(rawv, coff_) _Pragma("unroll") for (int j = 0; j < 6; ++j) { const int row = r0 - 1 + j; const bool ok = row >= sbase && row < sbase + L; \
-                rawv[j] = ok ? *(const u32x4*)(proj + (size_t)row * NPROJ + (coff_)) : (u32x4){0u, 0u, 0u, 0u}; }
-#define E1_CONV(rawv, wp_, wst_, outv) do { float w0_[8], w1_[8], w2_[8]; \
-                { const f32x4 a_ = *(const f32x4*)(wp_), b_ = *(const f32x4*)((wp_) + 4), c_ = *(const f32x4*)((wp_) + (wst_)), d_ = *(const f32x4*)((wp_) + (wst_) + 4), e_ = *(const f32x4*)((wp_) + 2 * (wst_)), f_ = *(const f32x4*)((wp_) + 2 * (wst_) + 4); \
-                  _Pragma("unroll") for (int j = 0; j < 4; ++j) { w0_[j] = a_[j]; w0_[4 + j] = b_[j]; w1_[j] = c_[j]; w1_[4 + j] = d_[j]; w2_[j] = e_[j]; w2_[4 + j] = f_[j]; } } \
-                _Pragma("unroll") for (int o = 0; o < 4; ++o) { float p0[8], p1[8], p2[8]; unpack8(rawv[o], p0); unpack8(rawv[o + 1], p1); unpack8(rawv[o + 2], p2); \
-                  _Pragma("unroll") for (int j = 0; j < 8; ++j) outv[o][j] = w0_[j] * p0[j] + w1_[j] * p1[j] + w2_[j] * p2[j]; } } while (0)
-            { u32x4 rq[6], rk[6]; E1_LOAD(rq, 8 * lane); E1_LOAD(rk, 512 + 8 * lane);
-              float oq[4][8], ok_[4][8]; E1_CONV(rq, wqk + 8 * lane, 1024, oq); E1_CONV(rk, wqk + 512 + 8 * lane, 1024, ok_);
-#pragma unroll
-              for (int o = 0; o < 4; ++o) {
-#pragma unroll
-                  for (int j = 0; j < 8; ++j) { oq[o][j] = silu_f(oq[o][j]); ok_[o][j] = silu_f(ok_[o][j]) * 0.08838834764831845f; }
-                  *(u32x4*)(QB + (size_t)(r0 + o) * 512 + 8 * lane) = pack8(oq[o]); *(u32x4*)(KB + (size_t)(r0 + o) * 512 + 8 * lane) = pack8(ok_[o]); } }
-            { u32x4 rv[6], r1[6], r2[6]; E1_LOAD(rv, 2064 + 8 * lane); E1_LOAD(r1, 2576 + 8 * lane); E1_LOAD(r2, 3088 + 8 * lane);
-              float ov[4][8], o1[4][8], o2[4][8]; E1_CONV(rv, why + 8 * lane, 1536, ov); E1_CONV(r1, why + 512 + 8 * lane, 1536, o1); E1_CONV(r2, why + 1024 + 8 * lane, 1536, o2);
-#pragma unroll
-              for (int o = 0; o < 4; ++o) { const int rl = 8 * wave + 4 * half + o;
-#pragma unroll
-                  for (int j = 0; j < 8; ++j) ov[o][j] *= o1[o][j];
-                  *(LAS u32x4*)(Ust + rl * 512 + 8 * lane) = pack8(ov[o]); *(LAS u32x4*)(Xst + rl * 512 + 8 * lane) = pack8(o2[o]); } }
-#undef E1_LOAD
-#undef E1_CONV
-        }
-        __syncthreads();
-        for (int idx = tid; idx < 8192; idx += NTHR) { const int c = idx & 511, g = (idx >> 9) & 7, ten = idx >> 12;
-            const LAS bf16* src = (ten ? Xst : Ust) + (8 * g) * 512 + c;
-            u32x4 o; o.x = (unsigned)src[0] | ((unsigned)src[512] << 16); o.y = (unsigned)src[1024] | ((unsigned)src[1536] << 16);
-            o.z = (unsigned)src[2048] | ((unsigned)src[2560] << 16); o.w = (unsigned)src[3072] | ((unsigned)src[3584] << 16);
-            *(u32x4*)((ten ? X2T : UT) + (size_t)c * M + it * 64 + 8 * g) = o; }
-    }
+    { const float* qkb = (const float*)(ws + WS_QKBND); bf16* QB = (bf16*)(ws + WS_QB); const float* w = a.in[I_WCQK];
+      for (int i = bid * NTHR + tid; i < 96 * 1024; i += G * NTHR) { const int c = i & 1023, rr = i >> 10, pm = rr >> 1, which = rr & 1, row = pm * 256 + (which ? 255 : 0);
+        int sbase, L; row_seq(row, sbase, L);
+        float prev, cur, next;
+        if (which == 0) { cur = qkb[(size_t)(pm * 4 + 0) * 1024 + c]; next = qkb[(size_t)(pm * 4 + 1) * 1024 + c]; prev = row > sbase ? qkb[(size_t)((pm - 1) * 4 + 3) * 1024 + c] : 0.f; }
+        else { cur = qkb[(size_t)(pm * 4 + 3) * 1024 + c]; prev = qkb[(size_t)(pm * 4 + 2) * 1024 + c]; next = row < sbase + L - 1 ? qkb[(size_t)((pm + 1) * 4 + 0) * 1024 + c] : 0.f; }
+        const float v = silu_f(w[c] * prev + w[1024 + c] * cur + w[2048 + c] * next) * (c >= 512 ? 0.08838834764831845f : 1.0f);
+        QB[(size_t)(c >> 9) * ((size_t)M * 512) + (size_t)row * 512 + (c & 511)] = (bf16)(pk2(v, 0.f) & 0xffffu); } }
+    bg_convert(a, lds, 0, bid, G, tid);
     const float* gates = (const float*)(ws + WS_GATES); const float* bg = a.in[I_BGATES];
     float* aS = (float*)(ws + WS_AS); float* MSv = (float*)(ws + WS_MS); float* bS = (float*)(ws + WS_BS);
-    if (G > M / 64) { if (bid >= M / 64) bg_convert(a, lds, 0, bid - M / 64, G - M / 64, tid); } else bg_convert(a, lds, 0, bid, G, tid);
-    const int sw0 = (G > M / 64) ? (bid - M / 64) * NWAVES + wave : gw, sws = (G > M / 64) ? (G - M / 64) * NWAVES : NGW;
-    for (int it = sw0; it < 160 && it >= 0; it += sws) {
+    for (int it = wave * G + bid; it < 160; it += NGW) {
         const int seq = it >> 3, h = (it >> 1) & 3, dir = it & 1;
         const int L = seq < 16 ? 256 : 2048, base = seq < 16 ? seq * 256 : MPR + (seq - 16) * 2048, per = L / 64;
         const float m0 = seq < 16 ? 0.f : a.in[I_STM][((seq - 16) * 2 + dir) * 4 + h];
@@ -734,7 +741,7 @@
 
 DI void mlstm_unit(const Args& a, LAS unsigned char* lds, int seq, int h, int qt, int tid, int lane, int wave) {
     unsigned char* ws = a.ws;
-    const bf16* QB = (const bf16*)(ws + WS_QB); const bf16* KB = (const bf16*)(ws + WS_KB); const bf16* proj = (const bf16*)(ws + WS_PROJ);
+    const bf16* QB = (const bf16*)(ws + WS_QB); const bf16* KB = (const bf16*)(ws + WS_KB); const bf16* VO = (const bf16*)(ws + WS_VO);
     const float* aS = (const float*)(ws + WS_AS); const float* MSv = (const float*)(ws + WS_MS); const float* bS = (const float*)(ws + WS_BS);
     float* hscr = a.out + OFF_K;
     bf16* ycat = (bf16*)(ws + WS_H);
@@ -822,7 +829,7 @@
         u32x4 kreg[2], vreg[2]; float areg = 0.f;
 #define ML_LOAD(kt_) do { const int kr0_ = base + 64 * (kt_); _Pragma("unroll") for (int i_ = 0; i_ < 2; ++i_) { const int c_ = tid + NTHR * i_; \
             kreg[i_] = *(const u32x4*)(KB + (size_t)(kr0_ + (c_ >> 4)) * 512 + h * 128 + (c_ & 15) * 8); \
-            vreg[i_] = *(const u32x4*)(proj + (size_t)(kr0_ + (c_ & 63)) * NPROJ + 1024 + h * 128 + (c_ >> 6) * 8); } \
+            vreg[i_] = *(const u32x4*)(VO + (size_t)(kr0_ + (c_ & 63)) * 1024 + h * 128 + (c_ >> 6) * 8); } \
             if (tid < 64) areg = aS[(size_t)(kr0_ + tid) * 8 + dir * 4 + h]; } while (0)
         ML_LOAD(kt_lo);
 #pragma unroll 1
@@ -884,7 +891,7 @@
                     asm volatile("" ::: "memory"); }
             ss += __shfl_xor(ss, 32);
             const float rs = rsqrtf(ss * (1.f / 128.f) + EPS);
-            const float* gh = a.in[I_GMLSTM] + h * 128 + 4 * hh; const bf16* op = proj + (size_t)trow2 * NPROJ + 1536 + h * 128 + 4 * hh; bf16* yp = ycat + (size_t)trow2 * 1024 + h * 128 + 4 * hh;
+            const float* gh = a.in[I_GMLSTM] + h * 128 + 4 * hh; const bf16* op = VO + (size_t)trow2 * 1024 + 512 + h * 128 + 4 * hh; bf16* yp = ycat + (size_t)trow2 * 1024 + h * 128 + 4 * hh;
 #pragma unroll
             for (int eb = 0; eb < 4; ++eb)
 #pragma unroll
@@ -900,7 +907,7 @@
 }
 DI void mlstm_state_unit(const Args& a, LAS unsigned char* lds, int seq, int h, int dir, int blk, int tid, int lane, int wave) {
     unsigned char* ws = a.ws;
-    const bf16* KB = (const bf16*)(ws + WS_KB); const bf16* proj = (const bf16*)(ws + WS_PROJ);
+    const bf16* KB = (const bf16*)(ws + WS_KB); const bf16* VO = (const bf16*)(ws + WS_VO);
     const float* aS = (const float*)(ws + WS_AS); const float* MSv = (const float*)(ws + WS_MS); const float* bS = (const float*)(ws + WS_BS);
     asm volatile("" : "+v"(lane), "+v"(tid));
     const bool isS = seq >= 16; const int base = (isS ? MPR + (seq - 16) * 2048 : seq * 256) + 256 * blk, lastrow = base + (dir ? 0 : 255);
@@ -916,7 +923,7 @@
     float nacc = 0.f;
     u32x4 kreg[2], vreg[2]; float wreg[2];
 #define ST_LOAD(kt_) do { const int kr0_ = base + 64 * (kt_); _Pragma("unroll") for (int i_ = 0; i_ < 2; ++i_) { const int c_ = tid + NTHR * i_, key_ = c_ & 63, ch_ = c_ >> 6; \
-        kreg[i_] = *(const u32x4*)(KB + (size_t)(kr0_ + key_) * 512 + h * 128 + ch_ * 8); vreg[i_] = *(const u32x4*)(proj + (size_t)(kr0_ + key_) * NPROJ + 1024 + h * 128 + ch_ * 8); \
+        kreg[i_] = *(const u32x4*)(KB + (size_t)(kr0_ + key_) * 512 + h * 128 + ch_ * 8); vreg[i_] = *(const u32x4*)(VO + (size_t)(kr0_ + key_) * 1024 + h * 128 + ch_ * 8); \
         wreg[i_] = aS[(size_t)(kr0_ + key_) * 8 + dir * 4 + h]; } } while (0)
     ST_LOAD(0);
 #pragma unroll 1
@@ -990,7 +997,15 @@
 }
 DI void hyena_channel(const Args& a, LAS unsigned char* lds, int c, int tid, int lane, int wave) {
     unsigned char* ws = a.ws;
-    const bf16* UT = (const bf16*)(ws + WS_UT) + (size_t)c * M; const bf16* X2T = (const bf16*)(ws + WS_X2T) + (size_t)c * M;
+    const bf16* HV = (const bf16*)(ws + WS_HYT) + (size_t)c * M; const bf16* H1 = HV + (size_t)512 * M; const bf16* H2 = HV + (size_t)1024 * M;
+    const float* wch = a.in[I_WCHY] + c;
+    const float wv0 = wch[0], wv1 = wch[1536], wv2 = wch[3072], w10 = wch[512], w11 = wch[512 + 1536], w12 = wch[512 + 3072], w20 = wch[1024], w21 = wch[1024 + 1536], w22 = wch[1024 + 3072];
+#define HY_CONV8(g_, sb_, L_, uo_, xo_) do { const bool hp_ = (g_) > (sb_), hn_ = (g_) + 8 < (sb_) + (L_); float o_u[8], o_x[8]; \
+        _Pragma("unroll") for (int tn_ = 0; tn_ < 3; ++tn_) { const bf16* p_ = tn_ == 0 ? HV : (tn_ == 1 ? H1 : H2); const float k0_ = tn_ == 0 ? wv0 : (tn_ == 1 ? w10 : w20), k1_ = tn_ == 0 ? wv1 : (tn_ == 1 ? w11 : w21), k2_ = tn_ == 0 ? wv2 : (tn_ == 1 ? w12 : w22); \
+            float x_[8]; unpack8(*(const u32x4*)(p_ + (g_)), x_); const float xm_ = bf2f(p_[hp_ ? (g_) - 1 : (g_)]) * (hp_ ? 1.f : 0.f), xp_ = bf2f(p_[hn_ ? (g_) + 8 : (g_)]) * (hn_ ? 1.f : 0.f); \
+            _Pragma("unroll") for (int j_ = 0; j_ < 8; ++j_) { const float r_ = k0_ * (j_ ? x_[j_ ? j_ - 1 : 0] : xm_) + k1_ * x_[j_] + k2_ * (j_ < 7 ? x_[j_ < 7 ? j_ + 1 : 7] : xp_); \
+                if (tn_ == 0) o_u[j_] = r_; else if (tn_ == 1) o_u[j_] *= r_; else o_x[j_] = r_; } } \
+        uo_ = pack8(o_u); xo_ = pack8(o_x); } while (0)
     bf16* ycat = (bf16*)(ws + WS_H) + 512 + c; const float hb = a.in[I_HYB][c];
     const int lt = lane & 31, hh = lane >> 5, sg = (8 - (lt & 7)) & 7, i8 = (lt + 7) & ~7;
     LAS bf16* Ub = (LAS bf16*)(lds + HY_UB); LAS bf16* Xb = (LAS bf16*)(lds + HY_XB);
@@ -998,8 +1013,8 @@
     for (int i = tid; i < 24832 / 16; i += NTHR) *(LAS u32x4*)(lds + HY_UB + 16 * i) = (u32x4){0u, 0u, 0u, 0u};
     hy_build_copies(lds, (const bf16*)(ws + WS_R2048) + (size_t)c * 4096, 4096, tid);
     __syncthreads();
-    for (int i = tid; i < 1024; i += NTHR) { const int b = i >> 8, mch = i & 255; const size_t g = (size_t)MPR + b * 2048 + 8 * mch;
-        *(LAS u32x4*)(Ub + b * 2568 + 256 + 8 * mch) = *(const u32x4*)(UT + g); *(LAS u32x4*)(Xb + b * 2568 + 256 + 8 * mch) = *(const u32x4*)(X2T + g); }
+    for (int i = tid; i < 1024; i += NTHR) { const int b = i >> 8, mch = i & 255; const int sb = MPR + b * 2048, g = sb + 8 * mch; u32x4 uo, xo; HY_CONV8(g, sb, 2048, uo, xo);
+        *(LAS u32x4*)(Ub + b * 2568 + 256 + 8 * mch) = uo; *(LAS u32x4*)(Xb + b * 2568 + 256 + 8 * mch) = xo; }
     __syncthreads();
     { const int bq = lt & 3, Ib = 8 * wave + (lt >> 2);
       const unsigned abase = sg * HY_CP + 2 * (2048 + 8 + 8 * hh - i8), bbase = HY_UB + 2 * (bq * 2568 + 256 + 32 * Ib + 8 * hh);
@@ -1012,8 +1027,9 @@
     for (int i = tid; i < 24832 / 16; i += NTHR) *(LAS u32x4*)(lds + HY_UB + 16 * i) = (u32x4){0u, 0u, 0u, 0u};
     hy_build_copies(lds, (const bf16*)(ws + WS_R256) + (size_t)c * 512, 512, tid);
     __syncthreads();
-    { const int sq = tid >> 5, mch = tid & 31; const size_t g = (size_t)sq * 256 + 8 * mch;
-      *(LAS u32x4*)(Ub + sq * 776 + 256 + 8 * mch) = *(const u32x4*)(UT + g); *(LAS u32x4*)(Xb + sq * 776 + 256 + 8 * mch) = *(const u32x4*)(X2T + g); }
+    { const int sq = tid >> 5, mch = tid & 31; const int sb = sq * 256, g = sb + 8 * mch; u32x4 uo, xo; HY_CONV8(g, sb, 256, uo, xo);
+      *(LAS u32x4*)(Ub + sq * 776 + 256 + 8 * mch) = uo; *(LAS u32x4*)(Xb + sq * 776 + 256 + 8 * mch) = xo; }
+#undef HY_CONV8
     __syncthreads();
     if (wave < 4) { const int bq = 4 * wave + (lt & 3), Ib = lt >> 2;
       const unsigned abase = sg * HY_CP + 2 * (256 + 8 + 8 * hh - i8), bbase = HY_UB + 2 * (bq * 776 + 256 + 32 * Ib + 8 * hh);
@@ -1185,6 +1201,12 @@
     bf16* dlt = (bf16*)(ws + WS_DL);
     const float* xsB = a.in[I_XS] - (size_t)MPR * D;
     const int lo = a.ph_lo, hi = a.ph_hi;
+#ifndef MK_ALIGN
+#define MK_ALIGN true
+#endif
+#ifndef MK_SP2
+#define MK_SP2 true
+#endif
 #ifndef MK_ONLY
 #define MK_ONLY -1
 #endif
@@ -1197,22 +1219,26 @@
 #define PH(k, ...) if (IN(k)) { if (MK_REP(k) == 2) { __VA_ARGS__ xcd_barrier(bar); } { __VA_ARGS__ } SEAM(k); }
 #define GEMM_UP(l) do { pg8::Gemm g{hbuf, (const bf16*)(ws + WS_WUP) + (size_t)(l) * 5632 * 1024, M, 2 * FF, D}; pg8::StaticOrder S; S.init(M, 2 * FF, G, bid); \
             pg8::EpiFfn E{(bf16*)(ws + WS_FG), a.in[I_WCFFN] + (size_t)(l) * 3 * FF, (float*)(ws + WS_ABND), (float*)(ws + WS_GBND), (LAS float*)(lds + XCH_OFF)}; \
-            pg8::gemm_phase<pg8::EpiFfn, pg8::StaticOrder, true, true>(lds, g, S, E); } while (0)
+            pg8::gemm_phase<pg8::EpiFfn, pg8::StaticOrder, MK_ALIGN, MK_SP2>(lds, g, S, E); } while (0)
 #define GEMM_DOWN(l) do { pg8::Gemm g{(const bf16*)(ws + WS_FG), (const bf16*)(ws + WS_WDN) + (size_t)(l) * 1024 * FF, M, D, FF}; pg8::StaticOrder S; S.init(M, D, G, bid); \
             { pg8::Unit u_; for (int i_ = 0; S.next(i_, u_); ++i_) ffn_fix_panel(a, (l), u_.pm, tid); }     \
             pg8::EpiDelta E{dlt, modF + (size_t)(l) * 5 * 6144 + 5 * 1024}; \
-            pg8::gemm_phase<pg8::EpiDelta, pg8::StaticOrder, true, true>(lds, g, S, E); } while (0)
+            pg8::gemm_phase<pg8::EpiDelta, pg8::StaticOrder, MK_ALIGN, MK_SP2>(lds, g, S, E); } while (0)
     PH(0, ph_prologue(a, lds, tid, lane, wave, bid, G);)
     PH(1, ph_modf_norm0(a, lds, tid, lane, wave, bid, G);)
-    PH(2, pg8::Gemm g{hbuf, (const bf16*)(ws + WS_WAB), M, NPROJ, D}; pg8::StaticOrder S; S.init(M, NPROJ, G, bid);
-            pg8::EpiProj E{(bf16*)(ws + WS_PROJ), NPROJ, (float*)(ws + WS_GATES), 8};
-            pg8::gemm_phase<pg8::EpiProj, pg8::StaticOrder, true, true>(lds, g, S, E);)
+    PH(2, { pg8::Gemm g{hbuf, (const bf16*)(ws + WS_WAB), M, NPROJ, D}; pg8::StaticOrder S; S.init(M, NPROJ, G, bid);
+            pg8::EpiInAB E{(bf16*)(ws + WS_QB), (bf16*)(ws + WS_VO), (float*)(ws + WS_GATES), a.in[I_WCQK], (float*)(ws + WS_QKBND), (LAS float*)(lds + XCH_OFF)};
+            pg8::gemm_phase<pg8::EpiInAB, pg8::StaticOrder, MK_ALIGN, MK_SP2>(lds, g, S, E); }
+          {
+            pg8::Gemm g{(const bf16*)(ws + WS_WHY), hbuf, 1536, M, D}; pg8::StaticOrder S; const int nA = (M / 256) * (NPROJ / 256); S.init(1536, M, G, (bid + G - (nA % G)) % G);
+            pg8::EpiBf16<0> E{(bf16*)(ws + WS_HYT), M, nullptr, 0, 0, 1.f};
+            pg8::gemm_phase<pg8::EpiBf16<0>, pg8::StaticOrder, MK_ALIGN, MK_SP2>(lds, g, S, E); })
     PH(3, ph_e1(a, lds, tid, gw, NGW, lane, wave, bid, G);)
     PH(4, ph_mixers_a(a, lds, tid, lane, wave, bid, G);)
     PH(5, ph_mixers_b(a, lds, tid, lane, wave, bid, G);)
     PH(6, pg8::Gemm g{hbuf, (const bf16*)(ws + WS_WOAB), M, D, D}; pg8::StaticOrder S; S.init(M, D, G, bid);
             pg8::EpiDelta E{dlt, modF + 2 * 1024};
-            pg8::gemm_phase<pg8::EpiDelta, pg8::StaticOrder, true, true>(lds, g, S, E);
+            pg8::gemm_phase<pg8::EpiDelta, pg8::StaticOrder, MK_ALIGN, MK_SP2>(lds, g, S, E);
             { const int busy = (M / 256) * (D / 256); if (G > busy) { if (bid >= busy) bg_convert(a, lds, 1, bid - busy, G - busy, tid); } else bg_convert(a, lds, 1, bid, G, tid); })
     PH(7, ph_norm(a.in[I_XP], xsB, dlt, out, a.in[I_GFFN], modF, 3, 4, hbuf, gw, NGW, lane);)
     PH(8, GEMM_UP(0);)
@@ -1220,12 +1246,12 @@
     PH(10, ph_norm(out, out, dlt, out, a.in[I_GMIX] + D, modF + 5 * 6144, 0, 1, hbuf, gw, NGW, lane);)
     PH(11, pg8::Gemm g{hbuf, (const bf16*)(ws + WS_WC), M, 3 * D, D}; pg8::StaticOrder S; S.init(M, 3 * D, G, bid);
             pg8::EpiQKV E{(bf16*)(ws + WS_Q1), (size_t)(WS_K1 - WS_Q1) / 2};
-            pg8::gemm_phase<pg8::EpiQKV, pg8::StaticOrder, true, true>(lds, g, S, E);
+            pg8::gemm_phase<pg8::EpiQKV, pg8::StaticOrder, MK_ALIGN, MK_SP2>(lds, g, S, E);
             { const int nt_ = (M / 256) * (3 * D / 256), full = nt_ % G; if (full > 0 && full < G) { if (bid >= full) bg_convert(a, lds, 3, bid - full, G - full, tid); } else bg_convert(a, lds, 3, bid, G, tid); })
     PH(12, ph_attention(a, lds, tid, lane, wave, bid, G);)
     PH(13, pg8::Gemm g{hbuf, (const bf16*)(ws + WS_WOC), M, D, D}; pg8::StaticOrder S; S.init(M, D, G, bid);
             pg8::EpiDelta E{dlt, modF + 5 * 6144 + 2 * 1024};
-            pg8::gemm_phase<pg8::EpiDelta, pg8::StaticOrder, true, true>(lds, g, S, E);
+            pg8::gemm_phase<pg8::EpiDelta, pg8::StaticOrder, MK_ALIGN, MK_SP2>(lds, g, S, E);
             { const int busy = (M / 256) * (D / 256); if (G > busy) { if (bid >= busy) cache_out(a, bid - busy, G - busy, tid); } else cache_out(a, bid, G, tid); })
     PH(14, ph_norm(out, out, dlt, out, a.in[I_GFFN] + D, modF + 5 * 6144, 3, 4, hbuf, gw, NGW, lane);)
     PH(15, GEMM_UP(1);)
```
